# Optimization experiments

Hardware: AMD Instinct MI355X
Metric: run time of the kernel (lower is better)

## Reference

```python
"""Hybrid decoder block: parallel forgetting-attention (FoX) and MoBA block-sparse
attention branches read the same pre-RMSNorm input through one combined input
projection. Each branch has a SiLU gate path (Mamba-style widening), is projected
to D_MODEL, and the branches are merged by per-channel sigmoid gates computed from
the input, followed by one output projection and a residual add.

Inputs: x (BATCH, SEQ, D_MODEL) float32; per-layer parameters stacked on a
leading DEPTH axis. Output: (BATCH, SEQ, D_MODEL).
"""
import jax, jax.numpy as jnp
from jax import lax

D_MODEL = 1024
BATCH = 4
SEQ = 4096
DEPTH = 1

HEAD_DIM = 64
FOX_HEADS = 8
MOBA_HEADS = 8
FOX_WIDTH = FOX_HEADS * HEAD_DIM
MOBA_WIDTH = MOBA_HEADS * HEAD_DIM
ROPE_DIM = HEAD_DIM // 4
ROPE_THETA = 500000.0
FOX_Q_BLOCK = 128
FOX_FORGET_BIAS = 2.0
MOBA_BLOCK = 256
MOBA_TOPK = 3
MOBA_Q_CHUNK = 32
RMS_EPS = 1e-6
IN_SPLITS = (FOX_WIDTH, FOX_WIDTH, FOX_WIDTH, FOX_WIDTH,
             MOBA_WIDTH, MOBA_WIDTH, MOBA_WIDTH, MOBA_WIDTH,
             D_MODEL, D_MODEL, FOX_HEADS)
IN_WIDTH = 4 * FOX_WIDTH + 4 * MOBA_WIDTH + 2 * D_MODEL + FOX_HEADS


def rms_norm(x, g):
    xf = x.astype(jnp.float32)
    y = xf * lax.rsqrt(jnp.mean(xf * xf, axis=-1, keepdims=True) + RMS_EPS)
    return (y * g.astype(jnp.float32)).astype(x.dtype)


def split_cols(t, sizes):
    outs, off = [], 0
    for size in sizes:
        outs.append(t[..., off:off + size])
        off += size
    return outs


def to_heads(t, n_heads):
    b, s, _ = t.shape
    return t.reshape(b, s, n_heads, HEAD_DIM).transpose(0, 2, 1, 3)


def from_heads(t):
    b, h, s, d = t.shape
    return t.transpose(0, 2, 1, 3).reshape(b, s, h * d)


def partial_rope(t, positions):
    half = ROPE_DIM // 2
    inv_freq = ROPE_THETA ** (-jnp.arange(0, half, dtype=jnp.float32) * 2.0 / ROPE_DIM)
    ang = positions.astype(jnp.float32)[:, None] * inv_freq[None, :]
    cos, sin = jnp.cos(ang), jnp.sin(ang)
    tf = t.astype(jnp.float32)
    x1, x2, rest = tf[..., :half], tf[..., half:ROPE_DIM], tf[..., ROPE_DIM:]
    rot = jnp.concatenate([x1 * cos - x2 * sin, x2 * cos + x1 * sin, rest], axis=-1)
    return rot.astype(t.dtype)


def fox_attention(q, k, v, log_f):
    b, h, s, d = q.shape
    scale = d ** -0.5
    c = jnp.cumsum(log_f, axis=-1)
    kpos = jnp.arange(s)
    n_blocks = s // FOX_Q_BLOCK

    def one_block(i):
        start = i * FOX_Q_BLOCK
        qb = lax.dynamic_slice_in_dim(q, start, FOX_Q_BLOCK, axis=2)
        cb = lax.dynamic_slice_in_dim(c, start, FOX_Q_BLOCK, axis=2)
        logits = jnp.einsum("bhqd,bhkd->bhqk", qb, k).astype(jnp.float32) * scale
        logits = logits + cb[..., :, None] - c[..., None, :]
        qpos = start + jnp.arange(FOX_Q_BLOCK)
        logits = jnp.where(kpos[None, :] <= qpos[:, None], logits, -jnp.inf)
        p = jax.nn.softmax(logits, axis=-1)
        return jnp.einsum("bhqk,bhkd->bhqd", p.astype(v.dtype), v)

    out = lax.map(one_block, jnp.arange(n_blocks))
    return out.transpose(1, 2, 0, 3, 4).reshape(b, h, s, d)


def moba_attention(q, k, v):
    b, h, s, d = q.shape
    scale = d ** -0.5
    n_kb = -(-s // MOBA_BLOCK)
    s_pad = n_kb * MOBA_BLOCK
    pad = ((0, 0), (0, 0), (0, s_pad - s), (0, 0))
    q, k, v = jnp.pad(q, pad), jnp.pad(k, pad), jnp.pad(v, pad)
    kb = k.reshape(b, h, n_kb, MOBA_BLOCK, d)
    vb = v.reshape(b, h, n_kb, MOBA_BLOCK, d)
    k_mean = jnp.mean(kb.astype(jnp.float32), axis=3)
    n_sel = min(MOBA_TOPK, n_kb)
    blk_ids = jnp.arange(n_kb)
    b_ix = jnp.arange(b)[:, None, None, None]
    h_ix = jnp.arange(h)[None, :, None, None]
    n_chunks = s_pad // MOBA_Q_CHUNK

    def one_chunk(ci):
        start = ci * MOBA_Q_CHUNK
        own = start // MOBA_BLOCK
        qc = lax.dynamic_slice_in_dim(q, start, MOBA_Q_CHUNK, axis=2)
        gate = jnp.einsum("bhtd,bhnd->bhtn", qc.astype(jnp.float32), k_mean)
        gate = jnp.where(blk_ids < own, gate, -jnp.inf)
        _, sel = lax.top_k(gate, n_sel)
        valid = sel < own
        k_sel = kb[b_ix, h_ix, sel]
        v_sel = vb[b_ix, h_ix, sel]
        s_sel = jnp.einsum("bhtd,bhtnld->bhtnl", qc, k_sel).astype(jnp.float32) * scale
        s_sel = jnp.where(valid[..., None], s_sel, -jnp.inf)
        s_sel = s_sel.reshape(b, h, MOBA_Q_CHUNK, n_sel * MOBA_BLOCK)
        k_own = lax.dynamic_index_in_dim(kb, own, axis=2, keepdims=False)
        v_own = lax.dynamic_index_in_dim(vb, own, axis=2, keepdims=False)
        s_own = jnp.einsum("bhtd,bhld->bhtl", qc, k_own).astype(jnp.float32) * scale
        qpos = start + jnp.arange(MOBA_Q_CHUNK)
        kpos = own * MOBA_BLOCK + jnp.arange(MOBA_BLOCK)
        s_own = jnp.where(kpos[None, :] <= qpos[:, None], s_own, -jnp.inf)
        p = jax.nn.softmax(jnp.concatenate([s_sel, s_own], axis=-1), axis=-1).astype(v.dtype)
        p_sel = p[..., :n_sel * MOBA_BLOCK].reshape(b, h, MOBA_Q_CHUNK, n_sel, MOBA_BLOCK)
        p_own = p[..., n_sel * MOBA_BLOCK:]
        return (jnp.einsum("bhtnl,bhtnld->bhtd", p_sel, v_sel)
                + jnp.einsum("bhtl,bhld->bhtd", p_own, v_own))

    out = lax.map(one_chunk, jnp.arange(n_chunks))
    out = out.transpose(1, 2, 0, 3, 4).reshape(b, h, s_pad, d)
    return out[:, :, :s]


def setup_inputs(seed: int = 0) -> dict:
    key = jax.random.key(seed)
    ks = jax.random.split(key, 12)
    f32 = jnp.float32
    x = jax.random.normal(ks[0], (BATCH, SEQ, D_MODEL), f32)
    norm_g = 1.0 + 0.02 * jax.random.normal(ks[1], (DEPTH, D_MODEL), f32)
    w_in = jax.random.normal(ks[2], (DEPTH, D_MODEL, IN_WIDTH), f32) * D_MODEL ** -0.5
    b_f = FOX_FORGET_BIAS + 0.1 * jax.random.normal(ks[3], (DEPTH, FOX_HEADS), f32)
    b_gate = 0.02 * jax.random.normal(ks[4], (DEPTH, 2, D_MODEL), f32)
    fox_q_g = 1.0 + 0.02 * jax.random.normal(ks[5], (DEPTH, HEAD_DIM), f32)
    fox_k_g = 1.0 + 0.02 * jax.random.normal(ks[6], (DEPTH, HEAD_DIM), f32)
    moba_q_g = 1.0 + 0.02 * jax.random.normal(ks[7], (DEPTH, HEAD_DIM), f32)
    moba_k_g = 1.0 + 0.02 * jax.random.normal(ks[8], (DEPTH, HEAD_DIM), f32)
    w_fox = jax.random.normal(ks[9], (DEPTH, FOX_WIDTH, D_MODEL), f32) * FOX_WIDTH ** -0.5
    w_moba = jax.random.normal(ks[10], (DEPTH, MOBA_WIDTH, D_MODEL), f32) * MOBA_WIDTH ** -0.5
    w_out = jax.random.normal(ks[11], (DEPTH, D_MODEL, D_MODEL), f32) * D_MODEL ** -0.5
    return {"x": x, "norm_g": norm_g, "w_in": w_in, "b_f": b_f, "b_gate": b_gate,
            "fox_q_g": fox_q_g, "fox_k_g": fox_k_g, "moba_q_g": moba_q_g,
            "moba_k_g": moba_k_g, "w_fox": w_fox, "w_moba": w_moba, "w_out": w_out}


def reference(x, norm_g, w_in, b_f, b_gate, fox_q_g, fox_k_g, moba_q_g, moba_k_g,
              w_fox, w_moba, w_out):
    seq = x.shape[1]
    positions = jnp.arange(seq, dtype=jnp.int32)
    for layer in range(DEPTH):
        h = rms_norm(x, norm_g[layer])
        proj = h @ w_in[layer]
        fq, fk, fv, fz, mq, mk, mv, mz, ga, gb, fl = split_cols(proj, IN_SPLITS)
        q = rms_norm(to_heads(fq, FOX_HEADS), fox_q_g[layer])
        k = rms_norm(to_heads(fk, FOX_HEADS), fox_k_g[layer])
        v = to_heads(fv, FOX_HEADS)
        log_f = jax.nn.log_sigmoid((fl + b_f[layer]).astype(jnp.float32)).transpose(0, 2, 1)
        y_fox = from_heads(fox_attention(q, k, v, log_f)) * jax.nn.silu(fz)
        q = partial_rope(rms_norm(to_heads(mq, MOBA_HEADS), moba_q_g[layer]), positions)
        k = partial_rope(rms_norm(to_heads(mk, MOBA_HEADS), moba_k_g[layer]), positions)
        v = to_heads(mv, MOBA_HEADS)
        y_moba = from_heads(moba_attention(q, k, v)) * jax.nn.silu(mz)
        merged = (jax.nn.sigmoid(ga + b_gate[layer, 0]) * (y_fox @ w_fox[layer])
                  + jax.nn.sigmoid(gb + b_gate[layer, 1]) * (y_moba @ w_moba[layer]))
        x = x + merged @ w_out[layer]
    return x
```

## Files before the change

### kernel.hip

```cpp
#include <hip/hip_runtime.h>
#include <cstdio>
#include <cstdint>

#define LAS __attribute__((address_space(3)))
typedef _Float16 h16;
typedef _Float16 f16x8 __attribute__((ext_vector_type(8)));
typedef _Float16 f16x2 __attribute__((ext_vector_type(2)));
typedef float f32x2 __attribute__((ext_vector_type(2)));
typedef float f32x4 __attribute__((ext_vector_type(4)));
typedef float f32x16 __attribute__((ext_vector_type(16)));
typedef unsigned u32x4 __attribute__((ext_vector_type(4)));
typedef unsigned u32x2 __attribute__((ext_vector_type(2)));
typedef short s16x4 __attribute__((ext_vector_type(4)));

constexpr int BATCH = 4, SEQ = 4096, DM = 1024, NH = 8, HD = 64, M = BATCH * SEQ;
constexpr int IN_W = 6152, IN_WG = 6144;
constexpr float RMS_EPS = 1e-6f;
constexpr float LOG2E = 1.4426950408889634f;
constexpr float QSCALE = 0.125f * 1.4426950408889634f;
constexpr int NWAVES = 8;

constexpr size_t MiB = 1u << 20;
constexpr size_t WS_CTL = 0, CTL_ZERO_BYTES = 64 * 1024;
constexpr size_t WS_WIN = 2 * MiB;
constexpr size_t WS_WCAT = 14 * MiB;
constexpr size_t WS_WOUT = 16 * MiB;
constexpr size_t WS_ROPE = 18 * MiB;
constexpr size_t WS_LOGF = 19 * MiB;
constexpr size_t WS_CUM = 19 * MiB + 512 * 1024;
constexpr size_t WS_KMEAN = 20 * MiB;
constexpr size_t WS_GTAB = 21 * MiB;
constexpr size_t WS_IRS = 21 * MiB + 256 * 1024;
constexpr size_t WS_XN = 32 * MiB;
constexpr size_t WS_Y = 224 * MiB;
constexpr size_t WS_BUFS = 64 * MiB;
constexpr size_t BUF_ELEMS = (size_t)M * 512;
constexpr size_t WS_MERGED = 64 * MiB;
constexpr size_t WS_GA = 192 * MiB, WS_GB = 208 * MiB;
constexpr size_t WS_END = 256 * MiB;

constexpr int RING_BYTES = 131072;
constexpr int LDS_BYTES = 147456;

__device__ __forceinline__ int lane_fresh() { unsigned z; asm volatile("v_mov_b32 %0, 0" : "=v"(z)); return (int)__builtin_amdgcn_mbcnt_hi(~0u, __builtin_amdgcn_mbcnt_lo(~0u, z)); }

namespace pg8 {
constexpr int BM = 256, BK = 64, HALF = 128, HTB = HALF * BK * 2, STAGE_BYTES = 8 * HTB, NXCD = 8, WGM = 8;
__host__ __device__ __forceinline__ int lds_byte(int r, int c) { const int st = (r >> 4) * 2 + (c >> 5), rr = r & 15, cc = c & 31, ob = rr * 64 + cc * 2; return st * 1024 + (ob ^ (((ob >> 9) & 1) << 5)); }
__host__ __device__ __forceinline__ void stage_rc(int b, int& R, int& C) { const int st = b / 1024, sb = b % 1024, swz = sb ^ (((sb >> 9) & 1) << 5); R = (st >> 1) * 16 + swz / 64; C = (st & 1) * 32 + (swz % 64) / 2; }
__host__ __device__ __forceinline__ int perm32(int rho) { const int n = rho >> 4, i = rho & 15; return 8 * (i >> 2) + 4 * n + (i & 3); }

struct Unit { int pm, pn; };
struct Gemm { const h16* A; const h16* Bt; int M, N, K; };

__device__ __forceinline__ int lane_fresh_() { return lane_fresh(); }
struct StaticOrder {
    int nM, nN, nwg, G, c;
    __host__ __device__ void init(int M_, int N_, int G_, int c_) { nM = M_ / BM; nN = N_ / BM; nwg = nM * nN; G = G_; c = c_; }
    __host__ __device__ bool next(int i, Unit& u) const {
        const long L = (long)i * G + c; if (L >= nwg) return false;
        int wgid = (int)L; { const int q = nwg / NXCD, r = nwg % NXCD, xcd = wgid % NXCD, off = wgid / NXCD; wgid = (xcd < r ? xcd * (q + 1) : r * (q + 1) + (xcd - r) * q) + off; }
        const int nig = WGM * nN, gid = wgid / nig, fm = gid * WGM, gsz = (nM - fm) < WGM ? (nM - fm) : WGM;
        u.pm = fm + ((wgid % nig) % gsz); u.pn = (wgid % nig) / gsz; return true;
    }
};

struct OneTile { int pm, pn; __host__ __device__ bool next(int i, Unit& u) const { if (i != 0) return false; u.pm = pm; u.pn = pn; return true; } };
struct DealtOrder {
    StaticOrder s;
    __host__ __device__ bool next(int i, Unit& u) const { if (!s.next(i, u)) return false; if (u.pn < 16) u.pn = (int)((0xDFCEBA9875643210ull >> (4 * u.pn)) & 15ull); return true; }
};

__device__ __forceinline__ unsigned cvt_pk_f16(float lo, float hi) { f32x2 v = {lo, hi}; f16x2 h = __builtin_convertvector(v, f16x2); return __builtin_bit_cast(unsigned, h); }

template <class Epi, class Sched, bool ALIGN_EPI = false, bool PEEL = false>
__device__ __forceinline__ void gemm_phase(LAS unsigned char* lds, const Gemm g, const Sched& S, const Epi& E) {
    const int tid = threadIdx.x, wid = __builtin_amdgcn_readfirstlane(tid >> 6), lane = tid & 63, wr = wid >> 2, wc = wid & 3, fr = lane & 15, fq = lane >> 4;
    const int K = g.K, nt = K / BK;
    unsigned voffA[2], voffB[2];
#pragma unroll
    for (int i = 0; i < 2; ++i) { int R, C; stage_rc(tid * 16 + i * 8192, R, C); const int Rb = 64 * (R >> 5) + perm32(R & 31);
        voffA[i] = (unsigned)(R * K + C) * 2u; voffB[i] = (unsigned)(Rb * K + C) * 2u; }
    const size_t kstep = (size_t)(BK * 2);
    const size_t hstep = (size_t)HALF * K * 2;
    const size_t bstep = (size_t)32 * K * 2;
    const size_t tstep = 2 * hstep;
    const unsigned ldsw = (unsigned)wid * 1024u;
    const int aoff = lds_byte(wr * 64 + fr, fq * 8), boff = lds_byte(wc * 32 + fr, fq * 8);
#define PG8_SA(b, h) (((b) * 2 + (h)) * HTB)
#define PG8_SB(b, h) ((4 + (b) * 2 + (h)) * HTB)
#define PG8_STAGE(bufoff, gbase, voff) do { _Pragma("unroll") for (int _i = 0; _i < 2; ++_i) \
        __builtin_amdgcn_global_load_lds((const unsigned*)((const char*)(gbase) + (voff)[_i]), (LAS unsigned*)(lds + (bufoff) + ldsw + _i * 8192), 16, 0, 0); } while (0)
#define PG8_LDA(dst, b, h) do { _Pragma("unroll") for (int m = 0; m < 4; ++m) _Pragma("unroll") for (int k = 0; k < 2; ++k) dst[m][k] = *(const LAS f16x8*)(lds + PG8_SA(b, h) + aoff + m * 2048 + k * 1024); } while (0)
#define PG8_LDB(dst, b, h) do { _Pragma("unroll") for (int n = 0; n < 2; ++n) _Pragma("unroll") for (int k = 0; k < 2; ++k) dst[n][k] = *(const LAS f16x8*)(lds + PG8_SB(b, h) + boff + n * 2048 + k * 1024); } while (0)
#define PG8_MMA(ai, bj, At, Bt) do { __builtin_amdgcn_s_setprio(1); _Pragma("unroll") for (int m = 0; m < 4; ++m) _Pragma("unroll") for (int n = 0; n < 2; ++n) _Pragma("unroll") for (int k = 0; k < 2; ++k) \
        acc[ai][bj][m][n] = __builtin_amdgcn_mfma_f32_16x16x32_f16(Bt[n][k], At[m][k], acc[ai][bj][m][n], 0, 0, 0); __builtin_amdgcn_s_setprio(0); } while (0)
#define PG8_WAIT_V(n) asm volatile("s_waitcnt vmcnt(" #n ")" ::: "memory")
#define PG8_WAIT_L(n) asm volatile("s_waitcnt lgkmcnt(" #n ")" ::: "memory")
#define PG8_BAR __builtin_amdgcn_s_barrier()
#define PG8_SCHED __builtin_amdgcn_sched_barrier(0)
    Unit cur, nxt; int ui = 0;
    if (!S.next(0, cur)) return;
    f32x4 acc[2][2][4][2];
#pragma unroll
    for (int a = 0; a < 2; ++a)
#pragma unroll
        for (int b = 0; b < 2; ++b)
#pragma unroll
            for (int m = 0; m < 4; ++m)
#pragma unroll
                for (int n = 0; n < 2; ++n) acc[a][b][m][n] = (f32x4){0.f, 0.f, 0.f, 0.f};
    f16x8 At[4][2], B0[2][2], B1[2][2];
    const char* cA = (const char*)g.A + (size_t)cur.pm * tstep; const char* cB = (const char*)g.Bt + (size_t)cur.pn * tstep;
    PG8_STAGE(PG8_SB(0, 0), cB, voffB); PG8_STAGE(PG8_SB(0, 1), cB + bstep, voffB); PG8_STAGE(PG8_SA(0, 0), cA, voffA); PG8_STAGE(PG8_SA(0, 1), cA + hstep, voffA);
    if (wr == 1) PG8_BAR;
    PG8_WAIT_V(2); PG8_BAR;
    PG8_STAGE(PG8_SB(1, 0), cB + kstep, voffB); PG8_STAGE(PG8_SA(1, 0), cA + kstep, voffA); PG8_STAGE(PG8_SB(1, 1), cB + bstep + kstep, voffB);
    PG8_WAIT_V(6); PG8_BAR;
    for (;;) {
        const bool has_next = S.next(ui + 1, nxt);
        const char* nA = has_next ? (const char*)g.A + (size_t)nxt.pm * tstep : cA; const char* nB = has_next ? (const char*)g.Bt + (size_t)nxt.pn * tstep : cB;
        int t = 0;
        if constexpr (PEEL) if (ui > 0) {
            const bool last = (t == nt - 2);
            if constexpr (Epi::MID) { if (t == nt / 2) E.mid(acc, cur, wr, wc, fr, fq); }
            const char* a1 = cA + (size_t)(t + 1) * kstep;
            const char* a2 = last ? nA : cA + (size_t)(t + 2) * kstep; const char* b2 = last ? nB : cB + (size_t)(t + 2) * kstep;
            const char* a3 = a2 + kstep; const char* b3 = b2 + kstep;
            PG8_LDB(B0, 0, 0); PG8_LDB(B1, 0, 1); PG8_SCHED; PG8_LDA(At, 0, 0); PG8_STAGE(PG8_SA(1, 1), a1 + hstep, voffA);
            PG8_WAIT_L(0); PG8_BAR; PG8_MMA(0, 0, At, B0); PG8_MMA(0, 1, At, B1); PG8_BAR; PG8_SCHED;
            PG8_LDA(At, 0, 1); PG8_STAGE(PG8_SB(0, 0), b2, voffB); PG8_STAGE(PG8_SB(0, 1), b2 + bstep, voffB); PG8_STAGE(PG8_SA(0, 0), a2, voffA);
            PG8_WAIT_L(0); PG8_BAR; PG8_MMA(1, 0, At, B0); PG8_MMA(1, 1, At, B1); PG8_BAR; PG8_SCHED;
            PG8_LDB(B0, 1, 0); PG8_LDB(B1, 1, 1); PG8_SCHED; PG8_LDA(At, 1, 0); PG8_STAGE(PG8_SA(0, 1), a2 + hstep, voffA);
            PG8_WAIT_V(8); PG8_WAIT_L(0); PG8_BAR; PG8_MMA(0, 0, At, B0); PG8_MMA(0, 1, At, B1); PG8_BAR; PG8_SCHED;
            PG8_LDA(At, 1, 1); PG8_STAGE(PG8_SB(1, 0), b3, voffB); PG8_STAGE(PG8_SB(1, 1), b3 + bstep, voffB); PG8_STAGE(PG8_SA(1, 0), a3, voffA);
            PG8_WAIT_V(8); PG8_WAIT_L(0); PG8_BAR; PG8_MMA(1, 0, At, B0); PG8_MMA(1, 1, At, B1); PG8_BAR; PG8_SCHED;
            t = 2;
        }
        for (; t < nt; t += 2) {
            const bool last = (t == nt - 2);
            if constexpr (Epi::MID) { if (t == nt / 2) E.mid(acc, cur, wr, wc, fr, fq); }
            const char* a1 = cA + (size_t)(t + 1) * kstep;
            const char* a2 = last ? nA : cA + (size_t)(t + 2) * kstep; const char* b2 = last ? nB : cB + (size_t)(t + 2) * kstep;
            const char* a3 = a2 + kstep; const char* b3 = b2 + kstep;
            PG8_LDB(B0, 0, 0); PG8_LDB(B1, 0, 1); PG8_SCHED; PG8_LDA(At, 0, 0); PG8_STAGE(PG8_SA(1, 1), a1 + hstep, voffA);
            PG8_WAIT_V(8); PG8_WAIT_L(0); PG8_BAR; PG8_MMA(0, 0, At, B0); PG8_MMA(0, 1, At, B1); PG8_BAR; PG8_SCHED;
            PG8_LDA(At, 0, 1); PG8_STAGE(PG8_SB(0, 0), b2, voffB); PG8_STAGE(PG8_SB(0, 1), b2 + bstep, voffB); PG8_STAGE(PG8_SA(0, 0), a2, voffA);
            PG8_WAIT_V(8); PG8_WAIT_L(0); PG8_BAR; PG8_MMA(1, 0, At, B0); PG8_MMA(1, 1, At, B1); PG8_BAR; PG8_SCHED;
            PG8_LDB(B0, 1, 0); PG8_LDB(B1, 1, 1); PG8_SCHED; PG8_LDA(At, 1, 0); PG8_STAGE(PG8_SA(0, 1), a2 + hstep, voffA);
            PG8_WAIT_V(8); PG8_WAIT_L(0); PG8_BAR; PG8_MMA(0, 0, At, B0); PG8_MMA(0, 1, At, B1); PG8_BAR; PG8_SCHED;
            PG8_LDA(At, 1, 1); PG8_STAGE(PG8_SB(1, 0), b3, voffB); PG8_STAGE(PG8_SB(1, 1), b3 + bstep, voffB); PG8_STAGE(PG8_SA(1, 0), a3, voffA);
            PG8_WAIT_V(8); PG8_WAIT_L(0); PG8_BAR; PG8_MMA(1, 0, At, B0); PG8_MMA(1, 1, At, B1); PG8_BAR; PG8_SCHED;
        }
        if constexpr (ALIGN_EPI) { if (wr == 0) PG8_BAR; }
        if constexpr (PEEL) { if (has_next) PG8_WAIT_V(0); }
        E(acc, cur, wr, wc, fr, fq);
        if (!has_next) break;
#pragma unroll
        for (int a = 0; a < 2; ++a)
#pragma unroll
            for (int b = 0; b < 2; ++b)
#pragma unroll
                for (int m = 0; m < 4; ++m)
#pragma unroll
                    for (int n = 0; n < 2; ++n) acc[a][b][m][n] = (f32x4){0.f, 0.f, 0.f, 0.f};
        cur = nxt; cA = nA; cB = nB; ++ui;
        if constexpr (ALIGN_EPI) { if (wr == 1) PG8_BAR; }
    }
    PG8_WAIT_V(0);
    if constexpr (!ALIGN_EPI) { if (wr == 0) PG8_BAR; }
    PG8_BAR;
#undef PG8_SA
#undef PG8_SB
#undef PG8_STAGE
#undef PG8_LDA
#undef PG8_LDB
#undef PG8_MMA
#undef PG8_WAIT_V
#undef PG8_WAIT_L
#undef PG8_BAR
#undef PG8_SCHED
}

__device__ __forceinline__ float sigmoidf_(float v) { return __builtin_amdgcn_rcpf(1.0f + __builtin_amdgcn_exp2f(-v * LOG2E)); }

struct EpiInProj {
    static constexpr bool MID = false;
    h16* bufs; h16* ga; h16* gb; const float* gtab; const float* bgate; const float* rope; float* kmean;
    __device__ __forceinline__ void operator()(f32x4 (&acc)[2][2][4][2], const Unit& u, int wr, int wc, int fr, int fq) const {
        const int l_ = lane_fresh(); fr = l_ & 15; fq = l_ >> 4;
        const int pn = u.pn;
        if (pn >= 16) {
            const int which = pn >= 20; unsigned char* g = (unsigned char*)(which ? gb : ga);
            const int pnl = pn - (which ? 20 : 16), colbase = pnl * 256 + 64 * wc + 8 * fq;
            f32x4 bv[2][2];
#pragma unroll
            for (int bj = 0; bj < 2; ++bj)
#pragma unroll
                for (int n = 0; n < 2; ++n) bv[bj][n] = *(const f32x4*)(bgate + which * 1024 + colbase + 32 * bj + 4 * n) * (-LOG2E) - 7.994353436858858f;
            const float qfloor = which ? 1.0f : 0.0f;
#pragma unroll
            for (int ai = 0; ai < 2; ++ai)
#pragma unroll
                for (int m = 0; m < 4; ++m) { const size_t row = (size_t)u.pm * 256 + 128 * ai + 64 * wr + 16 * m + fr; u32x4 w;
#pragma unroll
                    for (int bj = 0; bj < 2; ++bj)
#pragma unroll
                        for (int n = 0; n < 2; ++n) { unsigned pk = 0u;
#pragma unroll
                            for (int e = 0; e < 4; ++e) { const float ex = __builtin_amdgcn_exp2f(__builtin_fmaf(acc[ai][bj][m][n][e], -LOG2E, bv[bj][n][e]));
                                const float q = fmaxf(__builtin_amdgcn_rcpf(ex + 1.0f / 255.0f), qfloor); pk = __builtin_amdgcn_cvt_pk_u8_f32(q, e, pk); }
                            w[2 * bj + n] = pk; }
                    *(u32x4*)(g + row * 1024 + pnl * 256 + 64 * wc + 16 * fq) = w; __builtin_amdgcn_sched_barrier(0); }
            return;
        }
        const int grp = pn >> 1, head = 4 * (pn & 1) + wc, b = u.pm >> 4, blk = u.pm & 15;
        const bool do_norm = (grp == 0) | (grp == 1) | (grp == 4) | (grp == 5), do_rope = (grp == 4) | (grp == 5), do_silu = (grp == 3) | (grp == 7), do_kmean = (grp == 5);
        h16* dst = bufs + (size_t)grp * BUF_ELEMS + ((size_t)(b * NH + head) * SEQ) * HD + 8 * fq;
        const int tbase = blk * 256 + 64 * wr + fr;
        f32x4 gs[2][2];
        if (do_norm) { const float* gp = gtab + 64 * ((grp & 1) + ((grp >> 2) << 1));
#pragma unroll
            for (int bj = 0; bj < 2; ++bj)
#pragma unroll
                for (int n = 0; n < 2; ++n) gs[bj][n] = *(const f32x4*)(gp + 32 * bj + 8 * fq + 4 * n); }
        f32x4 cs[2][2];
#pragma unroll
        for (int bj = 0; bj < 2; ++bj)
#pragma unroll
            for (int n = 0; n < 2; ++n) cs[bj][n] = (f32x4){0.f, 0.f, 0.f, 0.f};
#pragma unroll
        for (int ai = 0; ai < 2; ++ai)
#pragma unroll
            for (int m = 0; m < 4; ++m) {
                const int t = tbase + 128 * ai + 16 * m;
                f32x4 v[2][2];
#pragma unroll
                for (int bj = 0; bj < 2; ++bj)
#pragma unroll
                    for (int n = 0; n < 2; ++n) v[bj][n] = acc[ai][bj][m][n];
                if (do_norm) {
                    float ss = 0.f;
#pragma unroll
                    for (int bj = 0; bj < 2; ++bj)
#pragma unroll
                        for (int n = 0; n < 2; ++n) { const f32x4 x = v[bj][n]; ss += (x[0] * x[0] + x[1] * x[1]) + (x[2] * x[2] + x[3] * x[3]); }
                    { auto p16 = __builtin_amdgcn_permlane16_swap(__float_as_uint(ss), __float_as_uint(ss), false, false); ss = __uint_as_float(p16[0]) + __uint_as_float(p16[1]);
                      auto p32 = __builtin_amdgcn_permlane32_swap(__float_as_uint(ss), __float_as_uint(ss), false, false); ss = __uint_as_float(p32[0]) + __uint_as_float(p32[1]); }
                    const float rstd = __builtin_amdgcn_rsqf(ss + 64.0f * RMS_EPS);
#pragma unroll
                    for (int bj = 0; bj < 2; ++bj)
#pragma unroll
                        for (int n = 0; n < 2; ++n) v[bj][n] = v[bj][n] * rstd * gs[bj][n];
                }
                if (do_rope) {
                    f32x4 pr[2];
#pragma unroll
                    for (int n = 0; n < 2; ++n)
#pragma unroll
                        for (int e = 0; e < 4; ++e) pr[n][e] = __int_as_float(__builtin_amdgcn_ds_bpermute((l_ ^ 16) << 2, __float_as_int(v[0][n][e])));
                    if (fq < 2) {
#pragma unroll
                        for (int n = 0; n < 2; ++n) { const f32x4 c = *(const f32x4*)(rope + t * 8 + 4 * n), s = *(const f32x4*)(rope + SEQ * 8 + t * 8 + 4 * n);
                            v[0][n] = (fq == 0) ? (v[0][n] * c - pr[n] * s) : (v[0][n] * c + pr[n] * s); }
                    }
                }
                if (do_kmean) {
#pragma unroll
                    for (int bj = 0; bj < 2; ++bj)
#pragma unroll
                        for (int n = 0; n < 2; ++n) cs[bj][n] += v[bj][n];
                }
                if (do_silu) {
#pragma unroll
                    for (int bj = 0; bj < 2; ++bj)
#pragma unroll
                        for (int n = 0; n < 2; ++n)
#pragma unroll
                            for (int e = 0; e < 4; ++e) v[bj][n][e] = v[bj][n][e] * __builtin_amdgcn_rcpf(1.0f + __builtin_amdgcn_exp2f(v[bj][n][e]));
                }
#pragma unroll
                for (int bj = 0; bj < 2; ++bj) { u32x4 w; w.x = cvt_pk_f16(v[bj][0][0], v[bj][0][1]); w.y = cvt_pk_f16(v[bj][0][2], v[bj][0][3]); w.z = cvt_pk_f16(v[bj][1][0], v[bj][1][1]); w.w = cvt_pk_f16(v[bj][1][2], v[bj][1][3]);
                    *(u32x4*)(dst + (size_t)t * HD + 32 * bj) = w; }
            }
        if (do_kmean) {
#pragma unroll
            for (int bj = 0; bj < 2; ++bj)
#pragma unroll
                for (int n = 0; n < 2; ++n)
#pragma unroll
                    for (int e = 0; e < 4; ++e) { float s = cs[bj][n][e];
#define DPPF_(x, ctrl) __int_as_float(__builtin_amdgcn_update_dpp(0, __float_as_int(x), ctrl, 0xF, 0xF, true))
                        s += DPPF_(s, 0xB1); s += DPPF_(s, 0x4E); s += DPPF_(s, 0x141); s += DPPF_(s, 0x140);
#undef DPPF_
                        if (fr == 0) atomicAdd(kmean + ((size_t)(b * NH + head) * 16 + blk) * HD + 32 * bj + 8 * fq + 4 * n + e, s * (1.0f / 256.0f)); }
        }
    }
};

struct EpiMerge {
    static constexpr bool MID = true;
    const unsigned char* __restrict__ ga; const unsigned char* __restrict__ gb; h16* __restrict__ out;
#define GATE_B(w, bj, n, e) ((float)(((w)[2 * (bj) + (n)] >> (8 * (e))) & 255u))
    __device__ __forceinline__ void mid(f32x4 (&acc)[2][2][4][2], const Unit& u, int wr, int wc, int fr, int fq) const {
        { const int l_ = lane_fresh(); fr = l_ & 15; fq = l_ >> 4; }
        const int col0 = u.pn * 256 + 64 * wc + 16 * fq;
#pragma unroll
        for (int ai = 0; ai < 2; ++ai) {
            u32x4 a[4], bb[4];
#pragma unroll
            for (int m = 0; m < 4; ++m) { const size_t row = (size_t)u.pm * 256 + 128 * ai + 64 * wr + 16 * m + fr;
                a[m] = *(const u32x4*)(ga + row * 1024 + col0); bb[m] = *(const u32x4*)(gb + row * 1024 + col0); }
            asm volatile("" ::: "memory");
#pragma unroll
            for (int m = 0; m < 4; ++m)
#pragma unroll
                for (int bj = 0; bj < 2; ++bj)
#pragma unroll
                    for (int n = 0; n < 2; ++n)
#pragma unroll
                        for (int e = 0; e < 4; ++e) acc[ai][bj][m][n][e] *= GATE_B(a[m], bj, n, e) * __builtin_amdgcn_rcpf(GATE_B(bb[m], bj, n, e));
            asm volatile("" ::: "memory"); }
    }
    __device__ __forceinline__ void operator()(f32x4 (&acc)[2][2][4][2], const Unit& u, int wr, int wc, int fr, int fq) const {
        { const int l_ = lane_fresh(); fr = l_ & 15; fq = l_ >> 4; }
        const int col0 = u.pn * 256 + 64 * wc;
        u32x4 bb[2][4];
#pragma unroll
        for (int ai = 0; ai < 2; ++ai)
#pragma unroll
            for (int m = 0; m < 4; ++m) { const size_t row = (size_t)u.pm * 256 + 128 * ai + 64 * wr + 16 * m + fr; bb[ai][m] = *(const u32x4*)(gb + row * 1024 + col0 + 16 * fq); }
        asm volatile("" ::: "memory");
        const float sc = 1.0f / 255.0f;
#pragma unroll
        for (int ai = 0; ai < 2; ++ai)
#pragma unroll
            for (int m = 0; m < 4; ++m) { const size_t row = (size_t)u.pm * 256 + 128 * ai + 64 * wr + 16 * m + fr;
#pragma unroll
                for (int bj = 0; bj < 2; ++bj) { const f32x4 v0 = acc[ai][bj][m][0] * sc, v1 = acc[ai][bj][m][1] * sc; u32x4 w;
                    w.x = cvt_pk_f16(v0[0] * GATE_B(bb[ai][m], bj, 0, 0), v0[1] * GATE_B(bb[ai][m], bj, 0, 1)); w.y = cvt_pk_f16(v0[2] * GATE_B(bb[ai][m], bj, 0, 2), v0[3] * GATE_B(bb[ai][m], bj, 0, 3));
                    w.z = cvt_pk_f16(v1[0] * GATE_B(bb[ai][m], bj, 1, 0), v1[1] * GATE_B(bb[ai][m], bj, 1, 1)); w.w = cvt_pk_f16(v1[2] * GATE_B(bb[ai][m], bj, 1, 2), v1[3] * GATE_B(bb[ai][m], bj, 1, 3));
                    *(u32x4*)(out + row * 1024 + col0 + 8 * fq + 32 * bj) = w; } }
    }
#undef GATE_B
};

struct EpiOut {
    static constexpr bool MID = false;
    const float* __restrict__ x; float* __restrict__ out; const h16* __restrict__ xn; const float* __restrict__ irs; const float* __restrict__ ng;
    __device__ __forceinline__ void operator()(f32x4 (&acc)[2][2][4][2], const Unit& u, int wr, int wc, int fr, int fq) const {
        { const int l_ = lane_fresh(); fr = l_ & 15; fq = l_ >> 4; }
        const int col0 = u.pn * 256 + 64 * wc + 8 * fq;
        f32x4 ig[2][2]; bool bad = false;
#pragma unroll
        for (int bj = 0; bj < 2; ++bj)
#pragma unroll
            for (int n = 0; n < 2; ++n) { const f32x4 g = *(const f32x4*)(ng + col0 + 32 * bj + 4 * n);
#pragma unroll
                for (int e = 0; e < 4; ++e) { bad |= !(fabsf(g[e]) >= 0.00390625f); ig[bj][n][e] = __builtin_amdgcn_rcpf(g[e]); } }
        if (!__any(bad)) {
            u32x4 xh[2][4][2]; float rs[2][4];
#pragma unroll
            for (int ai = 0; ai < 2; ++ai)
#pragma unroll
                for (int m = 0; m < 4; ++m) { const size_t row = (size_t)u.pm * 256 + 128 * ai + 64 * wr + 16 * m + fr; rs[ai][m] = irs[row];
#pragma unroll
                    for (int bj = 0; bj < 2; ++bj) xh[ai][m][bj] = *(const u32x4*)(xn + row * 1024 + col0 + 32 * bj); }
            asm volatile("" ::: "memory");
#pragma unroll
            for (int ai = 0; ai < 2; ++ai)
#pragma unroll
                for (int m = 0; m < 4; ++m) { const size_t off = ((size_t)u.pm * 256 + 128 * ai + 64 * wr + 16 * m + fr) * 1024 + col0;
#pragma unroll
                    for (int bj = 0; bj < 2; ++bj) { const f16x8 hv = __builtin_bit_cast(f16x8, xh[ai][m][bj]);
#pragma unroll
                        for (int n = 0; n < 2; ++n) { f32x4 o;
#pragma unroll
                            for (int e = 0; e < 4; ++e) o[e] = __builtin_fmaf((float)hv[4 * n + e], rs[ai][m] * ig[bj][n][e], acc[ai][bj][m][n][e]);
                            *(f32x4*)(out + off + 32 * bj + 4 * n) = o; } } }
            asm volatile("" ::: "memory");
            return;
        }
#pragma unroll
        for (int ai = 0; ai < 2; ++ai) {
            f32x4 xv[4][2][2];
#pragma unroll
            for (int m = 0; m < 4; ++m) { const size_t off = ((size_t)u.pm * 256 + 128 * ai + 64 * wr + 16 * m + fr) * 1024 + col0;
#pragma unroll
                for (int bj = 0; bj < 2; ++bj)
#pragma unroll
                    for (int n = 0; n < 2; ++n) xv[m][bj][n] = *(const f32x4*)(x + off + 32 * bj + 4 * n); }
            asm volatile("" ::: "memory");
#pragma unroll
            for (int m = 0; m < 4; ++m) { const size_t off = ((size_t)u.pm * 256 + 128 * ai + 64 * wr + 16 * m + fr) * 1024 + col0;
#pragma unroll
                for (int bj = 0; bj < 2; ++bj)
#pragma unroll
                    for (int n = 0; n < 2; ++n) *(f32x4*)(out + off + 32 * bj + 4 * n) = xv[m][bj][n] + acc[ai][bj][m][n]; }
            asm volatile("" ::: "memory");
        }
    }
};
}

namespace fa {
constexpr int NW = 8, QBLK = 32, QB = 256, KVBLK = 64, PT = 64;
__device__ __forceinline__ int crow(int r, int hi) { return (r & 3) + 8 * (r >> 2) + 4 * hi; }
#define SBAR() __builtin_amdgcn_sched_barrier(0)
__device__ __forceinline__ void cmask(f32x16& p0, f32x16& p1, int jb, int qrel, int hi) {
    const float NEG = -INFINITY; int kb = 64 * jb + 4 * hi;
#pragma unroll
    for (int r = 0; r < 16; ++r) { int kv = kb + (r & 3) + 8 * (r >> 2); if (kv > qrel) p0[r] = NEG; if (kv + 32 > qrel) p1[r] = NEG; }
}
constexpr int NSLOT = 3, SLOTB = 8192;
constexpr int LDS_K = 0, LDS_V = NSLOT * SLOTB, LDS_WS = 2 * NSLOT * SLOTB, LDS_OST = LDS_WS + NW * 256 * 4, LDS_SEL = LDS_OST + NW * 4096, LDS_KM = LDS_SEL + 1024, LDS_END = LDS_KM + 4096;
__device__ __forceinline__ void glds16(const void* gsrc, unsigned lds_dst) { unsigned keep;
    asm volatile("s_mov_b32 %0, m0\n\ts_mov_b32 m0, %2\n\ts_nop 0\n\tglobal_load_lds_dwordx4 %1, off\n\ts_mov_b32 m0, %0" : "=&s"(keep) : "v"(gsrc), "s"(lds_dst) : "memory"); }
__device__ __forceinline__ void glds4(const void* gsrc, unsigned lds_dst) { unsigned keep;
    asm volatile("s_mov_b32 %0, m0\n\ts_mov_b32 m0, %2\n\ts_nop 0\n\tglobal_load_lds_dword %1, off\n\ts_mov_b32 m0, %0" : "=&s"(keep) : "v"(gsrc), "s"(lds_dst) : "memory"); }
__device__ __forceinline__ float max3f(float a, float b, float c) { float r; asm("v_max3_f32 %0, %1, %2, %3" : "=v"(r) : "v"(a), "v"(b), "v"(c)); return r; }
__device__ __forceinline__ float max2f(float a, float b) { float r; asm("v_max_f32_e32 %0, %1, %2" : "=v"(r) : "v"(a), "v"(b)); return r; }
__device__ __forceinline__ float fsub_s(float a, float b) { float r; asm("v_sub_f32_e32 %0, %1, %2" : "=v"(r) : "v"(a), "v"(b)); return r; }
__device__ __forceinline__ unsigned cvtpk_s(float lo, float hi) { f32x2 v = {lo, hi}; f16x2 b = __builtin_convertvector(v, f16x2); return __builtin_bit_cast(unsigned, b); }
#define WAIT_BAR(N) asm volatile("s_waitcnt vmcnt(" #N ") lgkmcnt(0)\n\ts_barrier" ::: "memory")
#define MFMA32(a, b, c) __builtin_amdgcn_mfma_f32_32x32x16_f16(a, b, c, 0, 0, 0)
typedef LAS const unsigned char* lds_cptr;
typedef short v4i16_t __attribute__((ext_vector_type(4)));
__device__ __forceinline__ void qkt(f32x16& p0, f32x16& p1, lds_cptr Kslot, const f16x8* qr, const f32x16& c0, const f32x16& c1, int r32, int hi) {
    lds_cptr kb = Kslot + hi * 1024 + r32 * 16;
#pragma unroll
    for (int d0 = 0; d0 < 4; ++d0) {
        const f16x8 b0 = *(const LAS f16x8*)(kb + d0 * 2048), b1 = *(const LAS f16x8*)(kb + d0 * 2048 + 512);
        if (d0 == 0) { p0 = MFMA32(b0, qr[0], c0); p1 = MFMA32(b1, qr[0], c1); }
        else { p0 = MFMA32(b0, qr[d0], p0); p1 = MFMA32(b1, qr[d0], p1); } }
}
__device__ __forceinline__ void kload8(f16x8* kf, lds_cptr kp) {
    kf[0] = *(const LAS f16x8*)(kp);        kf[1] = *(const LAS f16x8*)(kp + 512);
    kf[2] = *(const LAS f16x8*)(kp + 2048); kf[3] = *(const LAS f16x8*)(kp + 2560);
    kf[4] = *(const LAS f16x8*)(kp + 4096); kf[5] = *(const LAS f16x8*)(kp + 4608);
    kf[6] = *(const LAS f16x8*)(kp + 6144); kf[7] = *(const LAS f16x8*)(kp + 6656);
}
__device__ __forceinline__ void kload2(f16x8* kf, lds_cptr kp, int j) { kf[2 * j] = *(const LAS f16x8*)(kp + j * 2048); kf[2 * j + 1] = *(const LAS f16x8*)(kp + j * 2048 + 512); }
__device__ __forceinline__ s16x4 vtr(lds_cptr p) { return __builtin_bit_cast(s16x4, __builtin_amdgcn_ds_read_tr16_b64_v4i16((LAS v4i16_t*)p)); }
__device__ __forceinline__ float rowmax(const f32x16& p0, const f32x16& p1) {
    float a = max3f(p0[0], p0[1], p1[0]), b = max3f(p0[2], p0[3], p1[1]); a = max3f(a, p1[2], p1[3]);
#pragma unroll
    for (int r = 4; r < 16; r += 4) { a = max3f(a, p0[r], p0[r + 1]); b = max3f(b, p0[r + 2], p0[r + 3]); a = max3f(a, p1[r], p1[r + 1]); b = max3f(b, p1[r + 2], p1[r + 3]); }
    const float m = max2f(a, b);
    auto rr = __builtin_amdgcn_permlane32_swap(__float_as_uint(m), __float_as_uint(m), false, false);
    return max2f(__uint_as_float(rr[0]), __uint_as_float(rr[1]));
}
typedef short s16x8 __attribute__((ext_vector_type(8)));
#define F8(lo, hh) __builtin_bit_cast(f16x8, (s16x8){lo[0], lo[1], lo[2], lo[3], hh[0], hh[1], hh[2], hh[3]})
__device__ __forceinline__ void pv(f32x16* o, unsigned vb, f16x8 pa0, f16x8 pa1, f16x8 pa2, f16x8 pa3) {
#pragma unroll
    for (int d0 = 0; d0 < 2; ++d0) { s16x4 lo[4], hh[4];
#pragma unroll
        for (int ks = 0; ks < 4; ++ks) {
            asm volatile("ds_read_b64_tr_b16 %0,%1 offset:%c2" : "=&v"(lo[ks]) : "v"(vb), "i"(d0 * 4096 + ks * 1024) : "memory");
            asm volatile("ds_read_b64_tr_b16 %0,%1 offset:%c2" : "=&v"(hh[ks]) : "v"(vb), "i"(d0 * 4096 + ks * 1024 + 512) : "memory"); }
        asm volatile("s_waitcnt lgkmcnt(0)" ::: "memory"); SBAR();
        o[d0] = MFMA32(pa0, F8(lo[0], hh[0]), o[d0]);
        o[d0] = MFMA32(pa1, F8(lo[1], hh[1]), o[d0]);
        o[d0] = MFMA32(pa2, F8(lo[2], hh[2]), o[d0]);
        o[d0] = MFMA32(pa3, F8(lo[3], hh[3]), o[d0]);
    }
}

template <int TYPE, int THRL, bool FIXED>
__device__ __forceinline__ int attn_unit(LAS unsigned char* shm, int b, int h, int qb, const h16* Q, const h16* __restrict__ K, const h16* __restrict__ V, const h16* __restrict__ Zs, h16* Y,
                                         const float* __restrict__ cb2h, float cref2, int jstart, const float* __restrict__ kmeanh, float floor2,
                                         int rot0, const h16* nKt, const h16* nVt, const float* ncb1, int ntype) {
    int tid = threadIdx.x; asm volatile("" : "+v"(tid));
    const int lane = tid & 63, r32 = lane & 31, hi = lane >> 5; const int wid = __builtin_amdgcn_readfirstlane(tid >> 6);
    const size_t headoff = (size_t)(b * NH + h) * SEQ * HD; const int q0 = qb * QB;
    const h16* Qw = Q + headoff + (size_t)(q0 + wid * QBLK) * PT;
    const h16* Kh = K + headoff + (size_t)jstart * KVBLK * PT; const h16* Vh = V + headoff + (size_t)jstart * KVBLK * PT;
    const float* cbt = cb2h + jstart * KVBLK;
    const unsigned lds0 = (unsigned)(size_t)shm;
    LAS float* wsf = (LAS float*)(shm + LDS_WS) + wid * 256;
    unsigned selm = 0u;
    const h16* ksrc = Kh + (size_t)lane * PT + wid * 8;
    const h16* vsrc = Vh + (size_t)(16 * (wid & 3) + (lane >> 2)) * PT + (wid >> 2) * 32 + (lane & 3) * 8;
    const unsigned kdst = lds0 + LDS_K + wid * 1024, vdst = lds0 + LDS_V + wid * 1024;
#define DMA_K(t, slot) glds16(ksrc + (size_t)(t) * KVBLK * PT, (unsigned)__builtin_amdgcn_readfirstlane(kdst + (slot)))
#define DMA_V(t, slot) glds16(vsrc + (size_t)(t) * KVBLK * PT, (unsigned)__builtin_amdgcn_readfirstlane(vdst + (slot)))
#define DMA_B(t, line) glds4(cbt + (size_t)(t) * KVBLK + lane, (unsigned)__builtin_amdgcn_readfirstlane(lds0 + LDS_WS + wid * 1024 + 256 + (line) * 256))
    const unsigned vb0 = lds0 + LDS_V + ((lane >> 4) & 1) * 32 + (lane & 3) * 8 + (4 * hi + ((lane & 15) >> 2)) * 64;
    f16x8 kf[8];
    const lds_cptr kp0 = shm + LDS_K + hi * 1024 + r32 * 16; const lds_cptr vp0 = shm + LDS_V + ((lane >> 4) & 1) * 32 + (lane & 3) * 8 + (4 * hi + ((lane & 15) >> 2)) * 64;
    const int NT = (q0 + QB) / KVBLK - jstart;
#define NXTS(x) (((x) == (NSLOT - 1) * SLOTB) ? 0 : (x) + SLOTB)
    const int s0 = (rot0 < 0 ? 0 : rot0) * SLOTB, s1 = NXTS(s0), s2 = NXTS(s1);
    if (rot0 < 0) { DMA_K(0, s0); DMA_V(0, s0); DMA_K(1, s1); if (TYPE == 0) DMA_B(1, 1); }
    f16x8 qr[4];
#pragma unroll
    for (int d0 = 0; d0 < 4; ++d0) qr[d0] = *(const f16x8*)(Qw + (size_t)r32 * PT + d0 * 16 + hi * 8);
    if (TYPE == 1) {
        if (qb <= 3) selm = (2u << qb) - 1u;
        else {
            f32x16 gt = f32x16{};
#pragma unroll
            for (int d0 = 0; d0 < 4; ++d0) { const float* kp = kmeanh + (r32 & 15) * HD + 16 * d0 + 8 * hi; const f32x4 ka = *(const f32x4*)kp, kb = *(const f32x4*)(kp + 4);
                f16x8 kh, kl;
#pragma unroll
                for (int e = 0; e < 4; ++e) { const float va = (r32 < 16) ? ka[e] : 0.f, vb = (r32 < 16) ? kb[e] : 0.f; kh[e] = (h16)va; kh[4 + e] = (h16)vb; kl[e] = (h16)(va - (float)kh[e]); kl[4 + e] = (h16)(vb - (float)kh[4 + e]); }
                gt = MFMA32(kh, qr[d0], gt); gt = MFMA32(kl, qr[d0], gt); }
            float b0 = -INFINITY, b1 = -INFINITY, b2 = -INFINITY; int i0 = 0, i1 = 0, i2 = 0;
#pragma unroll
            for (int r = 0; r < 8; ++r) { const int n = (r & 3) + 8 * (r >> 2) + 4 * hi; const float gsum = (n < qb) ? gt[r] : -INFINITY;
                if (gsum > b0) { b2 = b1; i2 = i1; b1 = b0; i1 = i0; b0 = gsum; i0 = n; }
                else if (gsum > b1) { b2 = b1; i2 = i1; b1 = gsum; i1 = n; }
                else if (gsum > b2) { b2 = gsum; i2 = n; } }
            float c[6]; int ci[6];
            { auto r0 = __builtin_amdgcn_permlane32_swap(__float_as_uint(b0), __float_as_uint(b0), false, false); c[0] = __uint_as_float(r0[0]); c[3] = __uint_as_float(r0[1]);
              auto r1 = __builtin_amdgcn_permlane32_swap(__float_as_uint(b1), __float_as_uint(b1), false, false); c[1] = __uint_as_float(r1[0]); c[4] = __uint_as_float(r1[1]);
              auto r2 = __builtin_amdgcn_permlane32_swap(__float_as_uint(b2), __float_as_uint(b2), false, false); c[2] = __uint_as_float(r2[0]); c[5] = __uint_as_float(r2[1]);
              auto j0 = __builtin_amdgcn_permlane32_swap((unsigned)i0, (unsigned)i0, false, false); ci[0] = (int)j0[0]; ci[3] = (int)j0[1];
              auto j1 = __builtin_amdgcn_permlane32_swap((unsigned)i1, (unsigned)i1, false, false); ci[1] = (int)j1[0]; ci[4] = (int)j1[1];
              auto j2 = __builtin_amdgcn_permlane32_swap((unsigned)i2, (unsigned)i2, false, false); ci[2] = (int)j2[0]; ci[5] = (int)j2[1]; }
            float m0 = -INFINITY, m1 = -INFINITY, m2 = -INFINITY; int k0 = 0, k1 = 0, k2 = 0;
#pragma unroll
            for (int q = 0; q < 6; ++q) { const float gsum = c[q]; const int n = ci[q];
                if (gsum > m0 || (gsum == m0 && n < k0)) { m2 = m1; k2 = k1; m1 = m0; k1 = k0; m0 = gsum; k0 = n; }
                else if (gsum > m1 || (gsum == m1 && n < k1)) { m2 = m1; k2 = k1; m1 = gsum; k1 = n; }
                else if (gsum > m2 || (gsum == m2 && n < k2)) { m2 = gsum; k2 = n; } }
            selm = (1u << k0) | (1u << k1) | (1u << k2) | (1u << qb);
        }
    }
    float mhat = 0.f, l_reg = 0.f; f32x16 o[2]; o[0] = f32x16{}; o[1] = f32x16{};
    float nm = 0.f;
    f32x16 negm = f32x16{}; asm volatile("" : "+v"(negm));
#define NEGM_SET() do { _Pragma("unroll") for (int r = 0; r < 16; ++r) negm[r] = nm; asm volatile("" : "+v"(negm)); } while (0)
    float cm = 0.f;
    const int qrel = wid * QBLK + r32;
    f32x16 pA0, pA1, pB0, pB1;
    if (TYPE == 0) {
#pragma unroll
        for (int g4 = 0; g4 < 4; ++g4) { const f32x4 c0 = *(const f32x4*)(cbt + 8 * g4 + 4 * hi), c1 = *(const f32x4*)(cbt + 32 + 8 * g4 + 4 * hi);
#pragma unroll
            for (int e = 0; e < 4; ++e) { pA0[4 * g4 + e] = c0[e] + cref2; pA1[4 * g4 + e] = c1[e] + cref2; } }
    }
#define CMASK(P0, P1, t) do { int jb_ = (t) - (NT - 4); if (jb_ >= 0) cmask(P0, P1, jb_, qrel, hi); } while (0)
    bool resc = false;
    bool cur_sel = true;
    if (TYPE == 1) { cur_sel = (selm & 1u) != 0u; nm = cur_sel ? 0.f : -INFINITY;
#pragma unroll
        for (int r = 0; r < 16; ++r) { pA0[r] = nm; pA1[r] = nm; } }
#define RESC() do { if (resc) { asm volatile("s_waitcnt lgkmcnt(0)" ::: "memory"); \
      _Pragma("unroll") for (int d_ = 0; d_ < 2; ++d_) _Pragma("unroll") for (int r = 0; r < 16; ++r) o[d_][r] *= wsf[crow(r, hi)]; } } while (0)
    int sl_prev = s0, sl_cur = s0, sl_next = s1;
#define ROT() do { sl_prev = sl_cur; sl_cur = sl_next; sl_next = (sl_next == (NSLOT - 1) * SLOTB) ? 0 : sl_next + SLOTB; } while (0)
    if (rot0 < 0) DMA_K(2, s2);
    WAIT_BAR(3);
    qkt(pA0, pA1, shm + LDS_K + s0, qr, pA0, pA1, r32, hi);
    asm volatile("s_nop 15\n\ts_nop 7" : "+v"(pA0), "+v"(pA1)); CMASK(pA0, pA1, 0);
    { resc = false;
      const float dl = FIXED ? (-floor2 - 15.0f) : (TYPE == 0) ? (cref2 + cbt[(q0 - jstart * KVBLK) + wid * QBLK + r32]) : fmaxf(rowmax(pA0, pA1), floor2); mhat = dl;
#pragma unroll
      for (int r = 0; r < 16; ++r) { pA0[r] = fsub_s(pA0[r], dl); pA1[r] = fsub_s(pA1[r], dl); }
      if (TYPE == 0) cm = cref2 - mhat;
      else { nm = cur_sel ? -mhat : -INFINITY; NEGM_SET(); }
#pragma unroll
      for (int r = 0; r < 16; ++r) pA0[r] = __builtin_amdgcn_exp2f(pA0[r]); }
#pragma unroll
    for (int r = 0; r < 16; ++r) pA1[r] = __builtin_amdgcn_exp2f(pA1[r]);
    WAIT_BAR(0);
    DMA_K(3, s0); DMA_V(1, s1);
    ROT();
    kload8(kf, kp0 + sl_cur);
    WAIT_BAR(2);
    s16x4 vlo[8], vhi[8]; u32x4 pw0, pw1, pw2, pw3;
#define PKW(P, B) cvtpk_s(P[B], P[B + 1])
#define PAF(k) __builtin_bit_cast(f16x8, pw##k)
#define VFR(i) F8(vlo[i], vhi[i])
#define PIN(x) asm volatile("" : "+v"(x))
#define MX3(a, b, c) __builtin_fmaxf(__builtin_fmaxf((a), (b)), (c))
#define GAPA(MF, A0, A1, A2, A3, W0, W1, PW) do { MF; sacc += A0; sacc += A1; sacc += A2; sacc += A3; PIN(sacc); W0; W1; PIN(PW); SBAR(); } while (0)
#define EX(v) __builtin_amdgcn_exp2f(v)
#define GAPB(MF, X, B) do { MF; X[B] = EX(X[B]); X[B + 1] = EX(X[B + 1]); X[B + 2] = EX(X[B + 2]); X[B + 3] = EX(X[B + 3]); PIN(X); SBAR(); } while (0)
#define VRD(i) do { vlo[i] = vtr(vp_ + (((i) >> 2) * 4096 + ((i) & 3) * 1024)); vhi[i] = vtr(vp_ + (((i) >> 2) * 4096 + ((i) & 3) * 1024 + 512)); } while (0)
#define KRD(G, j) do { if (G) { kload2(kf, kp0 + sl_next, j); SBAR(); } } while (0)
#define CINIT(C0, C1, t, GB, LN) do { \
    if (TYPE == 0) { \
        _Pragma("unroll") for (int g4 = 0; g4 < 4; ++g4) { const f32x4 c0_ = *(const LAS f32x4*)(wsf + 64 + (LN) * 64 + 8 * g4 + 4 * hi), c1_ = *(const LAS f32x4*)(wsf + 96 + (LN) * 64 + 8 * g4 + 4 * hi); \
            _Pragma("unroll") for (int e = 0; e < 4; ++e) { C0[4 * g4 + e] = c0_[e] + cm; C1[4 * g4 + e] = c1_[e] + cm; } } \
        if (GB) { DMA_B((t) + 1, 1 - (LN)); } \
    } else { \
        if ((((t) + jstart) & 3) == 0) { const int jb2_ = ((t) + jstart) >> 2; cur_sel = ((selm >> jb2_) & 1u) != 0u; nm = cur_sel ? -mhat : -INFINITY; NEGM_SET(); } \
    } } while (0)
#define STEP(C0, C1, P0, P1, t, GK, GV, GL, LN) do { SBAR(); \
    CINIT(C0, C1, t, GL, LN); SBAR(); \
    const lds_cptr vp_ = vp0 + sl_prev; \
    VRD(0); SBAR(); float sacc = (P0[0] + P0[1]); __builtin_amdgcn_s_setprio(1);   \
    if (TYPE == 0) { \
    GAPA(C0 = MFMA32(kf[0], qr[0], C0), P0[2], P0[3], P0[4], P0[5],     pw0[0] = PKW(P0, 0), pw0[1] = PKW(P0, 2), pw0); \
    VRD(4); SBAR(); GAPA(C1 = MFMA32(kf[1], qr[0], C1), P0[6], P0[7], P0[8], P0[9],     pw0[2] = PKW(P0, 4), pw0[3] = PKW(P0, 6), pw0); \
    } else { \
    GAPA(C0 = MFMA32(kf[0], qr[0], negm), P0[2], P0[3], P0[4], P0[5],     pw0[0] = PKW(P0, 0), pw0[1] = PKW(P0, 2), pw0); \
    VRD(4); SBAR(); GAPA(C1 = MFMA32(kf[1], qr[0], negm), P0[6], P0[7], P0[8], P0[9],     pw0[2] = PKW(P0, 4), pw0[3] = PKW(P0, 6), pw0); \
    } \
    VRD(1); SBAR(); GAPA(C0 = MFMA32(kf[2], qr[1], C0),   P0[10], P0[11], P0[12], P0[13], pw1[0] = PKW(P0, 8), pw1[1] = PKW(P0, 10), pw1); \
    VRD(5); SBAR(); GAPA(C1 = MFMA32(kf[3], qr[1], C1),   P0[14], P0[15], P1[0], P1[1],   pw1[2] = PKW(P0, 12), pw1[3] = PKW(P0, 14), pw1); \
    VRD(2); SBAR(); GAPA(C0 = MFMA32(kf[4], qr[2], C0),   P1[2], P1[3], P1[4], P1[5],     pw2[0] = PKW(P1, 0), pw2[1] = PKW(P1, 2), pw2); \
    VRD(6); SBAR(); GAPA(C1 = MFMA32(kf[5], qr[2], C1),   P1[6], P1[7], P1[8], P1[9],     pw2[2] = PKW(P1, 4), pw2[3] = PKW(P1, 6), pw2); \
    VRD(3); SBAR(); GAPA(C0 = MFMA32(kf[6], qr[3], C0),   P1[10], P1[11], P1[12], P1[13], pw3[0] = PKW(P1, 8), pw3[1] = PKW(P1, 10), pw3); \
    VRD(7); SBAR(); GAPA(C1 = MFMA32(kf[7], qr[3], C1),   P1[14], P1[15], 0.f, 0.f,       pw3[2] = PKW(P1, 12), pw3[3] = PKW(P1, 14), pw3); \
    __builtin_amdgcn_s_setprio(0); l_reg += sacc; \
    if (GK) { DMA_K((t) + 3, sl_cur); } if (GV) { DMA_V((t) + 1, sl_next); } \
    CMASK(C0, C1, t); \
    resc = false; \
      \
    if (!FIXED && (TYPE != 0 || __any(floor2 + wsf[64 + (LN) * 64 + 63] + cm > (float)THRL))) { float a = MX3(C0[0], C0[1], C1[0]), b_ = MX3(C0[2], C0[3], C1[1]); a = MX3(a, C1[2], C1[3]); \
      _Pragma("unroll") for (int r = 4; r < 16; r += 4) { a = MX3(a, C0[r], C0[r + 1]); b_ = MX3(b_, C0[r + 2], C0[r + 3]); a = MX3(a, C1[r], C1[r + 1]); b_ = MX3(b_, C1[r + 2], C1[r + 3]); } \
      float rm = __builtin_fmaxf(a, b_); { auto rr = __builtin_amdgcn_permlane32_swap(__float_as_uint(rm), __float_as_uint(rm), false, false); rm = __builtin_fmaxf(__uint_as_float(rr[0]), __uint_as_float(rr[1])); } \
      resc = false; \
      if (__builtin_expect(__any(rm > (float)THRL), 0)) { const float dl = __builtin_fmaxf(rm, 0.f); mhat += dl; \
        _Pragma("unroll") for (int r = 0; r < 16; ++r) { C0[r] -= dl; C1[r] -= dl; } \
        if (TYPE == 0) cm = cref2 - mhat; \
        else { nm = cur_sel ? -mhat : -INFINITY; NEGM_SET(); } \
        const float f = __builtin_amdgcn_exp2f(-dl); l_reg *= f; if (hi == 0) wsf[r32] = f; resc = true; } } \
    SBAR(); __builtin_amdgcn_s_setprio(1); \
    GAPB(o[0] = MFMA32(PAF(0), VFR(0), o[0]), C0, 0); \
    GAPB(o[1] = MFMA32(PAF(0), VFR(4), o[1]), C0, 4); \
    KRD(GL, 0); GAPB(o[0] = MFMA32(PAF(1), VFR(1), o[0]), C0, 8); \
    KRD(GL, 1); GAPB(o[1] = MFMA32(PAF(1), VFR(5), o[1]), C0, 12); \
    KRD(GL, 2); GAPB(o[0] = MFMA32(PAF(2), VFR(2), o[0]), C1, 0); \
    KRD(GL, 3); GAPB(o[1] = MFMA32(PAF(2), VFR(6), o[1]), C1, 4); \
    GAPB(o[0] = MFMA32(PAF(3), VFR(3), o[0]), C1, 8); \
    GAPB(o[1] = MFMA32(PAF(3), VFR(7), o[1]), C1, 12); __builtin_amdgcn_s_setprio(0); \
    } while (0)
    int t = 1;
#undef CMASK
#define CMASK(P0, P1, t) do { } while (0)
    for (; t + 5 < NT; t += 2) {
        STEP(pB0, pB1, pA0, pA1, t, true, true, true, 1);     WAIT_BAR(2); RESC(); ROT();
        STEP(pA0, pA1, pB0, pB1, t + 1, true, true, true, 0); WAIT_BAR(2); RESC(); ROT();
    }
#undef CMASK
#define CMASK(P0, P1, t) do { int jb_ = (t) - (NT - 4); if (jb_ >= 0) cmask(P0, P1, jb_, qrel, hi); } while (0)
#define ENDW(tt) do { if ((tt) + 3 < NT) { WAIT_BAR(2); } else if ((tt) + 2 < NT) { WAIT_BAR(1); } else { WAIT_BAR(0); } } while (0)
    for (; t + 1 < NT; t += 2) {
        STEP(pB0, pB1, pA0, pA1, t, (t + 3 < NT), (t + 1 < NT), (t + 1 < NT), 1);         ENDW(t);     RESC(); ROT();
        STEP(pA0, pA1, pB0, pB1, t + 1, (t + 4 < NT), (t + 2 < NT), (t + 2 < NT), 0);     ENDW(t + 1); RESC(); ROT();
    }
    STEP(pB0, pB1, pA0, pA1, NT - 1, false, false, false, 1); RESC();
    u32x4 zq0, zq1, zq2, zq3; int rotn = -1;
    { const h16* Zw_ = Zs + headoff + (size_t)(q0 + wid * QBLK + (lane >> 3)) * PT + (lane & 7) * 8;
      asm volatile("global_load_dwordx4 %0, %1, off" : "=v"(zq0) : "v"(Zw_) : "memory");
      asm volatile("global_load_dwordx4 %0, %1, off" : "=v"(zq1) : "v"(Zw_ + 8 * PT) : "memory");
      asm volatile("global_load_dwordx4 %0, %1, off" : "=v"(zq2) : "v"(Zw_ + 16 * PT) : "memory");
      asm volatile("global_load_dwordx4 %0, %1, off" : "=v"(zq3) : "v"(Zw_ + 24 * PT) : "memory"); }
    if (ntype >= 0) { rotn = sl_next / SLOTB; const int a0 = sl_next, a1 = NXTS(a0), a2 = NXTS(a1);
        const h16* nks = nKt + (size_t)lane * PT + wid * 8; const h16* nvs = nVt + (size_t)(16 * (wid & 3) + (lane >> 2)) * PT + (wid >> 2) * 32 + (lane & 3) * 8;
        glds16(nks, (unsigned)__builtin_amdgcn_readfirstlane(kdst + a0)); glds16(nvs, (unsigned)__builtin_amdgcn_readfirstlane(vdst + a0));
        glds16(nks + (size_t)KVBLK * PT, (unsigned)__builtin_amdgcn_readfirstlane(kdst + a1));
        if (ntype == 0) glds4(ncb1 + lane, (unsigned)__builtin_amdgcn_readfirstlane(lds0 + LDS_WS + wid * 1024 + 256 + 256));
        glds16(nks + (size_t)2 * KVBLK * PT, (unsigned)__builtin_amdgcn_readfirstlane(kdst + a2)); }
    { float sacc = pB0[0] + pB0[1];
#pragma unroll
      for (int r = 2; r < 16; ++r) sacc += pB0[r];
#pragma unroll
      for (int r = 0; r < 16; ++r) sacc += pB1[r];
      l_reg += sacc;
      pw0 = (u32x4){PKW(pB0, 0), PKW(pB0, 2), PKW(pB0, 4), PKW(pB0, 6)}; pw1 = (u32x4){PKW(pB0, 8), PKW(pB0, 10), PKW(pB0, 12), PKW(pB0, 14)};
      pw2 = (u32x4){PKW(pB1, 0), PKW(pB1, 2), PKW(pB1, 4), PKW(pB1, 6)}; pw3 = (u32x4){PKW(pB1, 8), PKW(pB1, 10), PKW(pB1, 12), PKW(pB1, 14)};
      SBAR(); pv(o, vb0 + sl_cur, PAF(0), PAF(1), PAF(2), PAF(3)); }
#undef PKW
#undef PAF
#undef VFR
#undef PIN
#undef MX3
#undef GAPA
#undef GAPB
#undef EX
#undef VRD
#undef KRD
#undef STEP
#undef ENDW
#undef CINIT
    { auto rr = __builtin_amdgcn_permlane32_swap(__float_as_uint(l_reg), __float_as_uint(l_reg), false, false); l_reg = __uint_as_float(rr[0]) + __uint_as_float(rr[1]); }
    if (hi == 0) wsf[32 + r32] = l_reg; asm volatile("s_waitcnt lgkmcnt(0)" ::: "memory");
    float rli[16];
#pragma unroll
    for (int r = 0; r < 16; ++r) rli[r] = __builtin_amdgcn_rcpf(wsf[32 + crow(r, hi)] * -LOG2E);
    { LAS h16* stg = (LAS h16*)(shm + LDS_OST) + wid * 2048;
      int le = lane; asm volatile("" : "+v"(le));
      const int r32e = le & 31, hie = le >> 5;
#pragma unroll
      for (int r = 0; r < 16; ++r) { const int orow = crow(r, hie);
#pragma unroll
          for (int d0 = 0; d0 < 2; ++d0) stg[orow * 64 + d0 * 32 + r32e] = (h16)(o[d0][r] * rli[r]); }
      asm volatile("s_waitcnt lgkmcnt(0)" ::: "memory");
      h16* Yw = Y + ((size_t)b * SEQ + q0 + wid * QBLK) * 1024 + TYPE * 512 + h * HD;
      if (ntype == 0) asm volatile("s_waitcnt vmcnt(5)" : "+v"(zq0), "+v"(zq1), "+v"(zq2), "+v"(zq3) :: "memory");
      else if (ntype == 1) asm volatile("s_waitcnt vmcnt(4)" : "+v"(zq0), "+v"(zq1), "+v"(zq2), "+v"(zq3) :: "memory");
      else asm volatile("s_waitcnt vmcnt(0)" : "+v"(zq0), "+v"(zq1), "+v"(zq2), "+v"(zq3) :: "memory");
      f16x8 zq[4] = {__builtin_bit_cast(f16x8, zq0), __builtin_bit_cast(f16x8, zq1), __builtin_bit_cast(f16x8, zq2), __builtin_bit_cast(f16x8, zq3)};
#pragma unroll
      for (int i = 0; i < 4; ++i) { const int row = i * 8 + (le >> 3), ch = le & 7; const f16x8 ov = *(const LAS f16x8*)(stg + row * 64 + ch * 8);
          const f16x8 zv = zq[i];
          u32x4 w; w.x = cvtpk_s((float)ov[0] * (float)zv[0], (float)ov[1] * (float)zv[1]); w.y = cvtpk_s((float)ov[2] * (float)zv[2], (float)ov[3] * (float)zv[3]);
          w.z = cvtpk_s((float)ov[4] * (float)zv[4], (float)ov[5] * (float)zv[5]); w.w = cvtpk_s((float)ov[6] * (float)zv[6], (float)ov[7] * (float)zv[7]);
          *(u32x4*)(Yw + (size_t)row * 1024 + ch * 8) = w; } }
    asm volatile("s_waitcnt lgkmcnt(0)\n\ts_barrier" ::: "memory");
    return rotn;
#undef NXTS
#undef NEGM_SET
#undef DMA_K
#undef DMA_V
#undef DMA_B
#undef CMASK
#undef RESC
#undef ROT
}
#undef SBAR
#undef WAIT_BAR
#undef MFMA32
#undef F8
}

#define GAS __attribute__((address_space(1)))
typedef GAS unsigned gu32;
#define RLX_AGENT __ATOMIC_RELAXED, __HIP_MEMORY_SCOPE_AGENT
#define XB_TMO      128
#define XB_XCNT(j)  (256  + 64 * (j))
#define XB_XSUB(j)  (1280 + 64 * (j))
#define XB_XGEN(j)  (2304 + 64 * (j))
#define XB_TOP      3328
#define XB_TOPGEN   3392
#define XCD_BAR_WORDS 3456
#define XB_SPIN_CAP (1u << 18)

__device__ __forceinline__ unsigned xb_ld(unsigned* p)              { return __hip_atomic_load(p, __ATOMIC_RELAXED, __HIP_MEMORY_SCOPE_AGENT); }
__device__ __forceinline__ unsigned xb_add(unsigned* p, unsigned v) { return __hip_atomic_fetch_add(p, v, __ATOMIC_RELAXED, __HIP_MEMORY_SCOPE_AGENT); }
__device__ __forceinline__ unsigned xb_xcc_id() { return (unsigned)__builtin_amdgcn_s_getreg((3 << 11) | 20) & 0xFu; }
#define XB_SPIN(cond, bar) do { unsigned _sp = 0; while (cond) { __builtin_amdgcn_s_sleep(1); \
    if ((++_sp & 255u) == 0u) { if (xb_ld(&(bar)[XB_TMO])) break; if (_sp > XB_SPIN_CAP) { atomicAdd(&(bar)[XB_TMO], 1u); break; } } } } while (0)

struct XcdBarrier {
    unsigned* bar; unsigned x;
    volatile LAS unsigned* st;
};

__device__ __forceinline__ XcdBarrier xcd_barrier_post(unsigned* bar, volatile LAS unsigned* st) {
    XcdBarrier b; b.bar = bar; b.x = xb_xcc_id(); b.st = st;
    if (threadIdx.x == 0) st[4] = xb_add(&bar[XB_XCNT(b.x)], 1u) + 1u;
    return b;
}
__device__ __forceinline__ void xcd_barrier_complete(unsigned* bar, unsigned x, unsigned& nloc, unsigned& nx, unsigned& uni) {
    const unsigned G = gridDim.x * gridDim.y * gridDim.z;
    unsigned sum, cnt, mine, full, sp = 0u;
    for (;;) {
        sum = 0u; cnt = 0u; mine = 0u; full = 0u;
#pragma unroll
        for (unsigned j = 0; j < 16; ++j) { const unsigned c = xb_ld(&bar[XB_XCNT(j)]); sum += c; cnt += (c > 0u) ? 1u : 0u; mine = (j == x) ? c : mine; full += (j < 8u && c == 32u) ? 1u : 0u; }
        if (sum == G) break;
        __builtin_amdgcn_s_sleep(1);
        if ((++sp & 255u) == 0u) { if (xb_ld(&bar[XB_TMO])) break; if (sp > XB_SPIN_CAP) { atomicAdd(&bar[XB_TMO], 1u); break; } }
    }
    nloc = mine > 0u ? mine : 1u; nx = cnt > 0u ? cnt : 1u;
    uni = (sum == G && G == 256u && full == 8u) ? 1u : 2u;
}

__device__ __forceinline__ void xcd_barrier(const XcdBarrier& b) {
    asm volatile("s_waitcnt vmcnt(0)" ::: "memory");
    __syncthreads();
    if (threadIdx.x == 0) {
        unsigned* bar = b.bar;
        __builtin_amdgcn_s_waitcnt(0);
        unsigned nloc = b.st[0], nx = b.st[1];
        if (nloc == 0u) { unsigned uni; xcd_barrier_complete(bar, b.x, nloc, nx, uni); b.st[0] = nloc; b.st[1] = nx; b.st[2] = uni; }
        const unsigned old = xb_add(&bar[XB_XSUB(b.x)], 1u);
        const unsigned gen = old / nloc;
        if (old + 1u == (gen + 1u) * nloc) {
            __builtin_amdgcn_fence(__ATOMIC_RELEASE, "agent");
            asm volatile("s_waitcnt vmcnt(0)" ::: "memory");
            const unsigned og = xb_add(&bar[XB_TOP], 1u);
            const unsigned tg = og / nx;
            if (og + 1u == (tg + 1u) * nx) xb_add(&bar[XB_TOPGEN], 1u);
            else XB_SPIN(xb_ld(&bar[XB_TOPGEN]) == tg, bar);
            __builtin_amdgcn_fence(__ATOMIC_ACQUIRE, "agent");
            xb_add(&bar[XB_XGEN(b.x)], 1u);
            asm volatile("s_waitcnt vmcnt(0)" ::: "memory");
        } else {
            XB_SPIN(xb_ld(&bar[XB_XGEN(b.x)]) == gen, bar);
            __builtin_amdgcn_fence(__ATOMIC_ACQUIRE, "agent");
            asm volatile("s_waitcnt vmcnt(0)" ::: "memory");
        }
    }
    __syncthreads();
}

__device__ __forceinline__ float wave_sum(float v) {
#pragma unroll
    for (int o = 1; o < 64; o <<= 1) v += __shfl_xor(v, o);
    return v;
}
template <bool ZSC = false>
__device__ __forceinline__ void p0_transpose_item(const float* W, int ldw, h16* WT, int ldt, int nblk, LAS float* scr, int item, int lane) {
    const int kb = item / nblk, nb = item % nblk, k0 = 64 * kb, n0 = 32 * nb;
    const float wsc = (ZSC && n0 < 4096 && (((n0 >> 9) & 3) == 3)) ? -LOG2E : 1.0f;
#pragma unroll 8
    for (int i = 0; i < 32; ++i) { const int kk = 2 * i + (lane >> 5); scr[kk * 33 + (lane & 31)] = W[(size_t)(k0 + kk) * ldw + n0 + (lane & 31)] * wsc; }
    asm volatile("s_waitcnt lgkmcnt(0)" ::: "memory");
    const int c = lane & 7;
#pragma unroll
    for (int j = 0; j < 4; ++j) { const int n = (lane >> 3) + 8 * j; const LAS float* s = scr + (8 * c) * 33 + n;
        u32x4 o; o.x = pg8::cvt_pk_f16(s[0 * 33], s[1 * 33]); o.y = pg8::cvt_pk_f16(s[2 * 33], s[3 * 33]); o.z = pg8::cvt_pk_f16(s[4 * 33], s[5 * 33]); o.w = pg8::cvt_pk_f16(s[6 * 33], s[7 * 33]);
        *(u32x4*)(WT + (size_t)(n0 + n) * ldt + k0 + 8 * c) = o; }
    asm volatile("s_waitcnt lgkmcnt(0)" ::: "memory");
}
__device__ __forceinline__ void sincos_d(double a, double& s, double& c) {
    const double kq = rint(a * 0.63661977236758134308);
    double r = fma(-kq, 1.57079632679489655800e+00, a); r = fma(-kq, 6.12323399573676603587e-17, r);
    const int q = ((int)kq) & 3; const double r2 = r * r;
    const double sp = r * (1.0 + r2 * (-1.0 / 6 + r2 * (1.0 / 120 + r2 * (-1.0 / 5040 + r2 * (1.0 / 362880 + r2 * (-1.0 / 39916800 + r2 * (1.0 / 6227020800.0 + r2 * (-1.0 / 1307674368000.0))))))));
    const double cp = 1.0 + r2 * (-0.5 + r2 * (1.0 / 24 + r2 * (-1.0 / 720 + r2 * (1.0 / 40320 + r2 * (-1.0 / 3628800 + r2 * (1.0 / 479001600 + r2 * (-1.0 / 87178291200.0 + r2 * (1.0 / 20922789888000.0))))))));
    s = (q == 0) ? sp : (q == 1) ? cp : (q == 2) ? -sp : -cp;
    c = (q == 0) ? cp : (q == 1) ? -sp : (q == 2) ? -cp : sp;
}

#define XPREF 1
struct Args { const float* in[12]; float* out; unsigned char* ws; int ph_lo, ph_hi; };

__global__ void __launch_bounds__(NWAVES * 64, 2) fwd(Args args) {
    extern __shared__ __attribute__((aligned(16))) unsigned char lds_raw[];
    LAS unsigned char* lds = (LAS unsigned char*)lds_raw;
    const int tid = threadIdx.x, lane = tid & 63, wave = __builtin_amdgcn_readfirstlane(tid >> 6);
    const int G = gridDim.x; const int bx = blockIdx.x; const int vcu = (G % 8 == 0) ? (bx % 8) * (G / 8) + bx / 8 : bx;
    unsigned char* ws = args.ws;
    volatile LAS unsigned* MISC = (volatile LAS unsigned*)(lds + RING_BYTES);
    if (tid < 32) MISC[tid] = 0u;
    __syncthreads();
    XcdBarrier bar = xcd_barrier_post((unsigned*)(ws + WS_CTL) + 1024, MISC + 8);
    const float* x = args.in[0]; const float* norm_g = args.in[1]; const float* w_in = args.in[2]; const float* b_f = args.in[3]; const float* b_gate = args.in[4];
    const float* w_fox = args.in[9]; const float* w_moba = args.in[10]; const float* w_out = args.in[11];
    h16* Win_t = (h16*)(ws + WS_WIN); h16* Wcat_t = (h16*)(ws + WS_WCAT); h16* Wout_t = (h16*)(ws + WS_WOUT);
    float* rope = (float*)(ws + WS_ROPE); float* logf_ = (float*)(ws + WS_LOGF); float* cum = (float*)(ws + WS_CUM); float* kmean = (float*)(ws + WS_KMEAN); float* gtab = (float*)(ws + WS_GTAB);
    h16* XN = (h16*)(ws + WS_XN); h16* Y = (h16*)(ws + WS_Y); h16* bufs = (h16*)(ws + WS_BUFS); h16* MERGED = (h16*)(ws + WS_MERGED);
    h16* GA = (h16*)(ws + WS_GA); h16* GB = (h16*)(ws + WS_GB); float* irs = (float*)(ws + WS_IRS);
    const int lo = args.ph_lo, hi_ = args.ph_hi;
#define IN(k) (lo <= (k) && (k) < hi_)
#define GRID_BAR(k) do { if (IN(k) && IN((k) + 1)) xcd_barrier(bar); } while (0)

    if (IN(0)) {
        LAS float* scr = (LAS float*)(lds + wave * 16384);
        const int gw = vcu * NWAVES + wave, NGW = G * NWAVES;
        constexpr int I_IN = (DM / 64) * (IN_WG / 32), I_F = (512 / 64) * (DM / 32), I_O = (DM / 64) * (DM / 32);
        constexpr int NITEMS = I_IN + 2 * I_F + I_O;
        for (int it = gw; it < NITEMS; it += NGW) {
            int r = it;
            if (r < I_IN) { p0_transpose_item<true>(w_in, IN_W, Win_t, DM, IN_WG / 32, scr, r, lane); continue; } r -= I_IN;
            if (r < I_F) { p0_transpose_item(w_fox, DM, Wcat_t, DM, DM / 32, scr, r, lane); continue; } r -= I_F;
            if (r < I_F) { p0_transpose_item(w_moba, DM, Wcat_t + 512, DM, DM / 32, scr, r, lane); continue; } r -= I_F;
            p0_transpose_item(w_out, DM, Wout_t, DM, DM / 32, scr, r, lane);
        }
        { const int gid = bx * 512 + tid;
          if (gid < BATCH * NH * 16 * HD) kmean[gid] = 0.f;
          if (gid < 256) { const int wch = gid >> 6; const float* src = args.in[5 + wch]; gtab[gid] = src[gid & 63] * (((wch & 1) == 0) ? 8.0f * QSCALE : 8.0f); }
          if (gid < SEQ * 8) { const int pos = gid >> 3, i = gid & 7;
              const float invf = (i == 0) ? 1.0f : (i == 1) ? 0.1939227432012558f : (i == 2) ? 0.03760603070259094f : (i == 3) ? 0.007292664609849453f : (i == 4) ? 0.0014142135623842478f
                               : (i == 5) ? 0.00027424818836152554f : (i == 6) ? 5.3182957344688475e-05f : 1.0313385246263351e-05f;
              const float ang = (float)pos * invf; double s, c; sincos_d((double)ang, s, c); rope[gid] = (float)c; rope[SEQ * 8 + gid] = (float)s; } }
        __syncthreads();
        { LAS f32x4* gwl = (LAS f32x4*)lds;
          for (int i = tid; i < DM * 2; i += NWAVES * 64) { const int k = i >> 1, hf = i & 1; gwl[i] = *(const f32x4*)(w_in + (size_t)k * IN_W + IN_WG + 4 * hf) * norm_g[k]; } }
        __syncthreads();
        f32x4 gv[4]; f32x4 gw0[4][4], gw1[4][4];
#pragma unroll
        for (int j = 0; j < 4; ++j) { gv[j] = *(const f32x4*)(norm_g + 256 * j + 4 * lane);
#pragma unroll
            for (int e = 0; e < 4; ++e) { const LAS f32x4* wp = (const LAS f32x4*)lds + (256 * j + 4 * lane + e) * 2; gw0[j][e] = wp[0]; gw1[j][e] = wp[1]; } }
        const int hsel = (lane >> 3) & 7;
        const float bfl = b_f[((lane >> 5) & 1) * 4 + ((lane >> 4) & 1) * 2 + ((lane >> 3) & 1)];
        f32x4 v[4];
        if (gw < M) {
#pragma unroll
            for (int j = 0; j < 4; ++j) v[j] = ((const f32x4*)(x + (size_t)gw * DM) + lane)[64 * j]; }
        for (int m = gw; m < M; m += NGW) {
            f32x4 nv[4];
            const int mn = (m + NGW < M) ? m + NGW : m;
#pragma unroll
            for (int j = 0; j < 4; ++j) nv[j] = ((const f32x4*)(x + (size_t)mn * DM) + lane)[64 * j];
            float ss = 0.f; f32x4 d0 = {0.f, 0.f, 0.f, 0.f}, d1 = {0.f, 0.f, 0.f, 0.f};
#pragma unroll
            for (int j = 0; j < 4; ++j) { ss += (v[j].x * v[j].x + v[j].y * v[j].y) + (v[j].z * v[j].z + v[j].w * v[j].w);
#pragma unroll
                for (int e = 0; e < 4; ++e) { d0 += gw0[j][e] * v[j][e]; d1 += gw1[j][e] * v[j][e]; } }
            ss = wave_sum(ss);
            const float rvar = sqrtf(ss * (1.0f / DM) + RMS_EPS); const float rstd = 1.0f / rvar;
            if (lane == 0) irs[m] = rvar;
            f32x4 a4; { const bool up = (lane & 32) != 0; const f32x4 keep = up ? d1 : d0, send = up ? d0 : d1;
#pragma unroll
                for (int e = 0; e < 4; ++e) a4[e] = keep[e] + __shfl_xor(send[e], 32); }
            f32x2 a2; { const bool up = (lane & 16) != 0; const f32x2 keep = up ? (f32x2){a4[2], a4[3]} : (f32x2){a4[0], a4[1]}, send = up ? (f32x2){a4[0], a4[1]} : (f32x2){a4[2], a4[3]};
                a2[0] = keep[0] + __shfl_xor(send[0], 16); a2[1] = keep[1] + __shfl_xor(send[1], 16); }
            float a1; { const bool up = (lane & 8) != 0; const float keep = up ? a2[1] : a2[0], send = up ? a2[0] : a2[1]; a1 = keep + __shfl_xor(send, 8); }
            a1 += __shfl_xor(a1, 4); a1 += __shfl_xor(a1, 2); a1 += __shfl_xor(a1, 1);
            if ((lane & 7) == 0) { const float z = a1 * rstd + bfl; const float lf = fminf(z, 0.f) - log1pf(expf(-fabsf(z)));
                const int bb = m >> 12, t = m & 4095; const int hd = ((lane >> 5) & 1) * 4 + ((lane >> 4) & 1) * 2 + ((lane >> 3) & 1); logf_[(size_t)(bb * NH + hd) * SEQ + t] = lf; }
            u32x2* o8 = (u32x2*)(XN + (size_t)m * DM) + lane;
#pragma unroll
            for (int j = 0; j < 4; ++j) { const f32x4 hv = v[j] * rstd * gv[j]; u32x2 w; w.x = pg8::cvt_pk_f16(hv[0], hv[1]); w.y = pg8::cvt_pk_f16(hv[2], hv[3]); o8[64 * j] = w; }
#pragma unroll
            for (int j = 0; j < 4; ++j) v[j] = nv[j];
        }
        (void)hsel;
        __syncthreads();
    }

    GRID_BAR(0);

    if (IN(1)) {
        if (bx < BATCH * NH) {
            const float* lf = logf_ + (size_t)bx * SEQ + tid * 8; const f32x4 a = *(const f32x4*)lf, b4 = *(const f32x4*)(lf + 4);
            double pre[8]; double s = 0.0; const float vv[8] = {a[0], a[1], a[2], a[3], b4[0], b4[1], b4[2], b4[3]};
#pragma unroll
            for (int i = 0; i < 8; ++i) { s += (double)vv[i]; pre[i] = s; }
            double incl = s;
#pragma unroll
            for (int o = 1; o < 64; o <<= 1) { const double t = __shfl_up(incl, o); if (lane >= o) incl += t; }
            LAS double* wt = (LAS double*)lds;
            if (lane == 63) wt[wave] = incl;
            __syncthreads();
            double off = incl - s;
            for (int w = 0; w < wave; ++w) off += wt[w];
            float* cp = cum + (size_t)bx * SEQ + tid * 8;
            const double nl2e = -1.4426950408889634;
            *(f32x4*)cp = (f32x4){(float)((off + pre[0]) * nl2e), (float)((off + pre[1]) * nl2e), (float)((off + pre[2]) * nl2e), (float)((off + pre[3]) * nl2e)};
            *(f32x4*)(cp + 4) = (f32x4){(float)((off + pre[4]) * nl2e), (float)((off + pre[5]) * nl2e), (float)((off + pre[6]) * nl2e), (float)((off + pre[7]) * nl2e)};
            __syncthreads();
        }
        pg8::Gemm g{XN, Win_t, M, IN_WG, DM}; pg8::DealtOrder S; S.s.init(M, IN_WG, G, bx);
        pg8::EpiInProj E{bufs, GA, GB, gtab, b_gate, rope, kmean};
        pg8::gemm_phase<pg8::EpiInProj, pg8::DealtOrder, true, true>(lds, g, S, E);
    }

    GRID_BAR(1);

    if (IN(2)) {
        const int vcu2 = ((MISC[10] == 1u) && (MISC[12] != 0u) && G == 256) ? (int)bar.x * 32 + ((int)MISC[12] - 1) : vcu;
        const int bh = vcu2 >> 3, s = vcu2 & 7, b = bh >> 3, h = bh & 7;
        if (G == 256) {
            const float* cb2h = cum + (size_t)bh * SEQ;
            float gq = fabsf(gtab[lane]) * (0.125f / QSCALE), gk = fabsf(gtab[64 + lane]) * 0.125f, mq = fabsf(gtab[128 + lane]) * (0.125f / QSCALE), mk = fabsf(gtab[192 + lane]) * 0.125f;
#pragma unroll
            for (int o = 1; o < 64; o <<= 1) { gq = fmaxf(gq, __shfl_xor(gq, o)); gk = fmaxf(gk, __shfl_xor(gk, o)); mq = fmaxf(mq, __shfl_xor(mq, o)); mk = fmaxf(mk, __shfl_xor(mk, o)); }
            const float lmax2f = 8.0f * gq * gk * LOG2E * 1.02f, lmax2m = 8.0f * mq * mk * LOG2E * 1.02f;
            const int qbA = s, qbB = 15 - s; int jsA, jsB;
            { const float ceA = (lane < 4 * qbA + 4) ? cb2h[64 * lane + 63] : 0.f, ceB = (lane < 4 * qbB + 4) ? cb2h[64 * lane + 63] : 0.f, cuA = cb2h[256 * qbA], cuB = cb2h[256 * qbB];
              const unsigned long long bA = __ballot((lane < 4 * qbA + 4) && ((ceA - cuA) + 2.0f * lmax2f >= -34.0f)), bB = __ballot((lane < 4 * qbB + 4) && ((ceB - cuB) + 2.0f * lmax2f >= -34.0f));
              jsA = __builtin_amdgcn_readfirstlane(bA ? (int)__builtin_ctzll(bA) : 0) & ~1; if (jsA > 4 * qbA) jsA = 4 * qbA;
              jsB = __builtin_amdgcn_readfirstlane(bB ? (int)__builtin_ctzll(bB) : 0) & ~1; if (jsB > 4 * qbB) jsB = 4 * qbB; }
            const size_t hoff = (size_t)bh * SEQ * HD;
            const h16 *FQ = bufs, *FK = bufs + BUF_ELEMS, *FV = bufs + 2 * BUF_ELEMS, *FZ = bufs + 3 * BUF_ELEMS, *MQ = bufs + 4 * BUF_ELEMS, *MK = bufs + 5 * BUF_ELEMS, *MV = bufs + 6 * BUF_ELEMS, *MZ = bufs + 7 * BUF_ELEMS;
            const float* kmh = kmean + (size_t)bh * 16 * HD;
            int rot = -1;
            rot = fa::attn_unit<0, 8, false>(lds, b, h, qbA, FQ, FK, FV, FZ, Y, cb2h, -cb2h[256 * qbA + 255], jsA, nullptr, lmax2f, rot,
                                             FK + hoff + (size_t)jsB * 64 * HD, FV + hoff + (size_t)jsB * 64 * HD, cb2h + jsB * 64 + 64, 0);
            rot = fa::attn_unit<0, 8, false>(lds, b, h, qbB, FQ, FK, FV, FZ, Y, cb2h, -cb2h[256 * qbB + 255], jsB, nullptr, lmax2f, rot, MK + hoff, MV + hoff, nullptr, 1);
            if (lmax2m <= 14.0f) {
                rot = fa::attn_unit<1, 8, true>(lds, b, h, qbA, MQ, MK, MV, MZ, Y, nullptr, 0.f, 0, kmh, -lmax2m, rot, MK + hoff, MV + hoff, nullptr, 1);
                (void)fa::attn_unit<1, 8, true>(lds, b, h, qbB, MQ, MK, MV, MZ, Y, nullptr, 0.f, 0, kmh, -lmax2m, rot, nullptr, nullptr, nullptr, -1);
            } else {
                rot = fa::attn_unit<1, 8, false>(lds, b, h, qbA, MQ, MK, MV, MZ, Y, nullptr, 0.f, 0, kmh, -lmax2m, rot, MK + hoff, MV + hoff, nullptr, 1);
                (void)fa::attn_unit<1, 8, false>(lds, b, h, qbB, MQ, MK, MV, MZ, Y, nullptr, 0.f, 0, kmh, -lmax2m, rot, nullptr, nullptr, nullptr, -1);
            }
        }
    }

    GRID_BAR(2);

    const bool uni = (MISC[10] == 1u) && (MISC[12] != 0u) && G == 256;
    pg8::OneTile T34;
    if (uni) { const int rk = (int)MISC[12] - 1; T34.pm = 8 * (int)bar.x + (rk & 7); T34.pn = rk >> 3; }
    else { pg8::StaticOrder S; S.init(M, DM, G, bx); pg8::Unit u0; u0.pm = 0; u0.pn = 0; (void)S.next(0, u0); T34.pm = u0.pm; T34.pn = u0.pn; }

    if (IN(3)) {
        pg8::Gemm g{Y, Wcat_t, M, DM, DM};
        pg8::EpiMerge E{(const unsigned char*)GA, (const unsigned char*)GB, MERGED};
        pg8::gemm_phase<pg8::EpiMerge, pg8::OneTile, false>(lds, g, T34, E);
    }

    GRID_BAR(3);

    if (IN(4)) {
        pg8::Gemm g{MERGED, Wout_t, M, DM, DM};
        pg8::EpiOut E{x, args.out, XN, irs, norm_g};
        pg8::gemm_phase<pg8::EpiOut, pg8::OneTile, false>(lds, g, T34, E);
    }
#undef IN
#undef GRID_BAR
}

extern "C" void kernel_launch(void* const* d_in, const int* in_sizes, int n_in, void* d_out, int out_size, void* d_ws, size_t ws_size, hipStream_t stream) {
    static int grid = 0;
    if (grid == 0) {
        if (n_in != 12 || in_sizes[0] != M * DM || out_size != M * DM || ws_size < WS_END) { fprintf(stderr, "kernel_launch: unexpected shapes (n_in %d, in0 %d, out %d, ws %zu)\n", n_in, n_in > 0 ? in_sizes[0] : -1, out_size, ws_size); grid = -1; return; }
        if (hipFuncSetAttribute((const void*)fwd, hipFuncAttributeMaxDynamicSharedMemorySize, LDS_BYTES) != hipSuccess) { fprintf(stderr, "kernel_launch: hipFuncSetAttribute failed\n"); grid = -1; return; }
        int dev = 0, cus = 0, per_cu = 0; (void)hipGetDevice(&dev); (void)hipDeviceGetAttribute(&cus, hipDeviceAttributeMultiprocessorCount, dev);
        if (hipOccupancyMaxActiveBlocksPerMultiprocessor(&per_cu, (const void*)fwd, NWAVES * 64, LDS_BYTES) != hipSuccess || per_cu < 1) { fprintf(stderr, "kernel_launch: occupancy query says %d blocks per CU\n", per_cu); grid = -1; return; }
        grid = cus;
        if (grid != 256) fprintf(stderr, "kernel_launch: %d CUs (built for 256)\n", grid);
    }
    if (grid < 0) return;
    Args a{};
    for (int i = 0; i < 12; ++i) a.in[i] = (const float*)d_in[i];
    a.out = (float*)d_out; a.ws = (unsigned char*)d_ws; a.ph_lo = 0; a.ph_hi = 5;
    if (hipMemsetAsync((char*)d_ws + WS_CTL, 0, CTL_ZERO_BYTES, stream) != hipSuccess) { fprintf(stderr, "kernel_launch: hipMemsetAsync failed\n"); return; }
    hipLaunchKernelGGL(fwd, dim3(grid), dim3(NWAVES * 64), LDS_BYTES, stream, a);
    const hipError_t e = hipPeekAtLastError();
    if (e != hipSuccess) fprintf(stderr, "kernel_launch: launch failed: %s (grid %d)\n", hipGetErrorString(e), grid);
}
```

Measured before the change: 445.9 us.

## Overlap cumsum with in-proj GEMM, replace final grid barrier with row flags, reorder attention

Moves the forget-gate cumsum into the in-projection GEMM prologue so it overlaps the first tile loads. Replaces the grid barrier between the merge GEMM and the output GEMM with per-row-block counters, so each output tile waits only for its four producer tiles. Reorders the attention units so MoBA runs before FoX, prefetches kmean and cumsum boundaries into LDS, and precomputes the gate max values in phase 0. It also adds nontemporal loads, DPP/permlane reductions, a fast log-sigmoid, a coalesced weight transpose and cheaper barrier fences. The weaker fences and flag-based sync add memory-ordering risk.

```diff
diff --git a/kernel.hip b/kernel.hip
--- a/kernel.hip
+++ b/kernel.hip
@@ -73,8 +73,30 @@
 
 __device__ __forceinline__ unsigned cvt_pk_f16(float lo, float hi) { f32x2 v = {lo, hi}; f16x2 h = __builtin_convertvector(v, f16x2); return __builtin_bit_cast(unsigned, h); }
 
-template <class Epi, class Sched, bool ALIGN_EPI = false, bool PEEL = false>
-__device__ __forceinline__ void gemm_phase(LAS unsigned char* lds, const Gemm g, const Sched& S, const Epi& E) {
+struct NoPre { __device__ __forceinline__ void operator()() const {} };
+struct CumsumPre { const float* logf_; float* cum; int bx; LAS unsigned char* lds;
+    __device__ __forceinline__ void operator()() const { const int tid = threadIdx.x, lane = tid & 63, wave = __builtin_amdgcn_readfirstlane(tid >> 6);
+        if (bx < BATCH * NH) {
+            const float* lf = logf_ + (size_t)bx * SEQ + tid * 8; const f32x4 a = *(const f32x4*)lf, b4 = *(const f32x4*)(lf + 4);
+            double pre[8]; double s = 0.0; const float vv[8] = {a[0], a[1], a[2], a[3], b4[0], b4[1], b4[2], b4[3]};
+#pragma unroll
+            for (int i = 0; i < 8; ++i) { s += (double)vv[i]; pre[i] = s; }
+            double incl = s;
+#pragma unroll
+            for (int o = 1; o < 64; o <<= 1) { const double t = __shfl_up(incl, o); if (lane >= o) incl += t; }
+            LAS double* wt = (LAS double*)(lds + RING_BYTES + 2048);
+            if (lane == 63) wt[wave] = incl;
+            __syncthreads();
+            double off = incl - s;
+            for (int w = 0; w < wave; ++w) off += wt[w];
+            float* cp = cum + (size_t)bx * SEQ + tid * 8;
+            const double nl2e = -1.4426950408889634;
+            *(f32x4*)cp = (f32x4){(float)((off + pre[0]) * nl2e), (float)((off + pre[1]) * nl2e), (float)((off + pre[2]) * nl2e), (float)((off + pre[3]) * nl2e)};
+            *(f32x4*)(cp + 4) = (f32x4){(float)((off + pre[4]) * nl2e), (float)((off + pre[5]) * nl2e), (float)((off + pre[6]) * nl2e), (float)((off + pre[7]) * nl2e)};
+        }
+    } };
+template <class Epi, class Sched, bool ALIGN_EPI = false, bool PEEL = false, int AUXA = 0, class Pre = NoPre, class Mid = NoPre>
+__device__ __forceinline__ void gemm_phase(LAS unsigned char* lds, const Gemm g, const Sched& S, const Epi& E, const Pre pre = Pre(), const Mid mid = Mid()) {
     const int tid = threadIdx.x, wid = __builtin_amdgcn_readfirstlane(tid >> 6), lane = tid & 63, wr = wid >> 2, wc = wid & 3, fr = lane & 15, fq = lane >> 4;
     const int K = g.K, nt = K / BK;
     unsigned voffA[2], voffB[2];
@@ -89,8 +111,9 @@
     const int aoff = lds_byte(wr * 64 + fr, fq * 8), boff = lds_byte(wc * 32 + fr, fq * 8);
 #define PG8_SA(b, h) (((b) * 2 + (h)) * HTB)
 #define PG8_SB(b, h) ((4 + (b) * 2 + (h)) * HTB)
-#define PG8_STAGE(bufoff, gbase, voff) do { _Pragma("unroll") for (int _i = 0; _i < 2; ++_i) \
-        __builtin_amdgcn_global_load_lds((const unsigned*)((const char*)(gbase) + (voff)[_i]), (LAS unsigned*)(lds + (bufoff) + ldsw + _i * 8192), 16, 0, 0); } while (0)
+#define PG8_STAGE(bufoff, gbase, voff) do { _Pragma("unroll") for (int _i = 0; _i < 2; ++_i) { \
+        if ((bufoff) < 4 * HTB) __builtin_amdgcn_global_load_lds((const unsigned*)((const char*)(gbase) + (voff)[_i]), (LAS unsigned*)(lds + (bufoff) + ldsw + _i * 8192), 16, 0, AUXA); \
+        else __builtin_amdgcn_global_load_lds((const unsigned*)((const char*)(gbase) + (voff)[_i]), (LAS unsigned*)(lds + (bufoff) + ldsw + _i * 8192), 16, 0, 0); } } while (0)
 #define PG8_LDA(dst, b, h) do { _Pragma("unroll") for (int m = 0; m < 4; ++m) _Pragma("unroll") for (int k = 0; k < 2; ++k) dst[m][k] = *(const LAS f16x8*)(lds + PG8_SA(b, h) + aoff + m * 2048 + k * 1024); } while (0)
 #define PG8_LDB(dst, b, h) do { _Pragma("unroll") for (int n = 0; n < 2; ++n) _Pragma("unroll") for (int k = 0; k < 2; ++k) dst[n][k] = *(const LAS f16x8*)(lds + PG8_SB(b, h) + boff + n * 2048 + k * 1024); } while (0)
 #define PG8_MMA(ai, bj, At, Bt) do { __builtin_amdgcn_s_setprio(1); _Pragma("unroll") for (int m = 0; m < 4; ++m) _Pragma("unroll") for (int n = 0; n < 2; ++n) _Pragma("unroll") for (int k = 0; k < 2; ++k) \
@@ -112,7 +135,8 @@
                 for (int n = 0; n < 2; ++n) acc[a][b][m][n] = (f32x4){0.f, 0.f, 0.f, 0.f};
     f16x8 At[4][2], B0[2][2], B1[2][2];
     const char* cA = (const char*)g.A + (size_t)cur.pm * tstep; const char* cB = (const char*)g.Bt + (size_t)cur.pn * tstep;
-    PG8_STAGE(PG8_SB(0, 0), cB, voffB); PG8_STAGE(PG8_SB(0, 1), cB + bstep, voffB); PG8_STAGE(PG8_SA(0, 0), cA, voffA); PG8_STAGE(PG8_SA(0, 1), cA + hstep, voffA);
+    PG8_STAGE(PG8_SB(0, 0), cB, voffB); PG8_STAGE(PG8_SB(0, 1), cB + bstep, voffB); mid(); PG8_STAGE(PG8_SA(0, 0), cA, voffA); PG8_STAGE(PG8_SA(0, 1), cA + hstep, voffA);
+    pre();
     if (wr == 1) PG8_BAR;
     PG8_WAIT_V(2); PG8_BAR;
     PG8_STAGE(PG8_SB(1, 0), cB + kstep, voffB); PG8_STAGE(PG8_SA(1, 0), cA + kstep, voffA); PG8_STAGE(PG8_SB(1, 1), cB + bstep + kstep, voffB);
@@ -310,7 +334,7 @@
             u32x4 a[4], bb[4];
 #pragma unroll
             for (int m = 0; m < 4; ++m) { const size_t row = (size_t)u.pm * 256 + 128 * ai + 64 * wr + 16 * m + fr;
-                a[m] = *(const u32x4*)(ga + row * 1024 + col0); bb[m] = *(const u32x4*)(gb + row * 1024 + col0); }
+                a[m] = __builtin_nontemporal_load((const u32x4*)(ga + row * 1024 + col0)); bb[m] = *(const u32x4*)(gb + row * 1024 + col0); }
             asm volatile("" ::: "memory");
 #pragma unroll
             for (int m = 0; m < 4; ++m)
@@ -329,7 +353,7 @@
 #pragma unroll
         for (int ai = 0; ai < 2; ++ai)
 #pragma unroll
-            for (int m = 0; m < 4; ++m) { const size_t row = (size_t)u.pm * 256 + 128 * ai + 64 * wr + 16 * m + fr; bb[ai][m] = *(const u32x4*)(gb + row * 1024 + col0 + 16 * fq); }
+            for (int m = 0; m < 4; ++m) { const size_t row = (size_t)u.pm * 256 + 128 * ai + 64 * wr + 16 * m + fr; bb[ai][m] = __builtin_nontemporal_load((const u32x4*)(gb + row * 1024 + col0 + 16 * fq)); }
         asm volatile("" ::: "memory");
         const float sc = 1.0f / 255.0f;
 #pragma unroll
@@ -363,9 +387,9 @@
 #pragma unroll
             for (int ai = 0; ai < 2; ++ai)
 #pragma unroll
-                for (int m = 0; m < 4; ++m) { const size_t row = (size_t)u.pm * 256 + 128 * ai + 64 * wr + 16 * m + fr; rs[ai][m] = irs[row];
-#pragma unroll
-                    for (int bj = 0; bj < 2; ++bj) xh[ai][m][bj] = *(const u32x4*)(xn + row * 1024 + col0 + 32 * bj); }
+                for (int m = 0; m < 4; ++m) { const size_t row = (size_t)u.pm * 256 + 128 * ai + 64 * wr + 16 * m + fr; rs[ai][m] = __builtin_nontemporal_load(irs + row);
+#pragma unroll
+                    for (int bj = 0; bj < 2; ++bj) xh[ai][m][bj] = __builtin_nontemporal_load((const u32x4*)(xn + row * 1024 + col0 + 32 * bj)); }
             asm volatile("" ::: "memory");
 #pragma unroll
             for (int ai = 0; ai < 2; ++ai)
@@ -501,7 +525,9 @@
         else {
             f32x16 gt = f32x16{};
 #pragma unroll
-            for (int d0 = 0; d0 < 4; ++d0) { const float* kp = kmeanh + (r32 & 15) * HD + 16 * d0 + 8 * hi; const f32x4 ka = *(const f32x4*)kp, kb = *(const f32x4*)(kp + 4);
+            for (int d0 = 0; d0 < 4; ++d0) { f32x4 ka, kb;
+                if (rot0 < 0) { const float* kp = kmeanh + (r32 & 15) * HD + 16 * d0 + 8 * hi; ka = *(const f32x4*)kp; kb = *(const f32x4*)(kp + 4); }
+                else { const LAS float* kp = (const LAS float*)(shm + LDS_KM) + (r32 & 15) * HD + 16 * d0 + 8 * hi; ka = *(const LAS f32x4*)kp; kb = *(const LAS f32x4*)(kp + 4); }
                 f16x8 kh, kl;
 #pragma unroll
                 for (int e = 0; e < 4; ++e) { const float va = (r32 < 16) ? ka[e] : 0.f, vb = (r32 < 16) ? kb[e] : 0.f; kh[e] = (h16)va; kh[4 + e] = (h16)vb; kl[e] = (h16)(va - (float)kh[e]); kl[4 + e] = (h16)(vb - (float)kh[4 + e]); }
@@ -611,7 +637,7 @@
     CMASK(C0, C1, t); \
     resc = false; \
       \
-    if (!FIXED && (TYPE != 0 || __any(floor2 + wsf[64 + (LN) * 64 + 63] + cm > (float)THRL))) { float a = MX3(C0[0], C0[1], C1[0]), b_ = MX3(C0[2], C0[3], C1[1]); a = MX3(a, C1[2], C1[3]); \
+    if (!FIXED && (TYPE != 0 || (floor2 > (float)THRL && __any(floor2 + wsf[64 + (LN) * 64 + 63] + cm > (float)THRL)))) { float a = MX3(C0[0], C0[1], C1[0]), b_ = MX3(C0[2], C0[3], C1[1]); a = MX3(a, C1[2], C1[3]); \
       _Pragma("unroll") for (int r = 4; r < 16; r += 4) { a = MX3(a, C0[r], C0[r + 1]); b_ = MX3(b_, C0[r + 2], C0[r + 3]); a = MX3(a, C1[r], C1[r + 1]); b_ = MX3(b_, C1[r + 2], C1[r + 3]); } \
       float rm = __builtin_fmaxf(a, b_); { auto rr = __builtin_amdgcn_permlane32_swap(__float_as_uint(rm), __float_as_uint(rm), false, false); rm = __builtin_fmaxf(__uint_as_float(rr[0]), __uint_as_float(rr[1])); } \
       resc = false; \
@@ -763,6 +789,7 @@
     uni = (sum == G && G == 256u && full == 8u) ? 1u : 2u;
 }
 
+template <bool NL_INV = true>
 __device__ __forceinline__ void xcd_barrier(const XcdBarrier& b) {
     asm volatile("s_waitcnt vmcnt(0)" ::: "memory");
     __syncthreads();
@@ -781,16 +808,20 @@
             if (og + 1u == (tg + 1u) * nx) xb_add(&bar[XB_TOPGEN], 1u);
             else XB_SPIN(xb_ld(&bar[XB_TOPGEN]) == tg, bar);
             __builtin_amdgcn_fence(__ATOMIC_ACQUIRE, "agent");
+            if constexpr (!NL_INV) asm volatile("s_waitcnt vmcnt(0)" ::: "memory");
             xb_add(&bar[XB_XGEN(b.x)], 1u);
             asm volatile("s_waitcnt vmcnt(0)" ::: "memory");
         } else {
             XB_SPIN(xb_ld(&bar[XB_XGEN(b.x)]) == gen, bar);
-            __builtin_amdgcn_fence(__ATOMIC_ACQUIRE, "agent");
+            if constexpr (NL_INV) __builtin_amdgcn_fence(__ATOMIC_ACQUIRE, "agent"); else asm volatile("" ::: "memory");
             asm volatile("s_waitcnt vmcnt(0)" ::: "memory");
         }
     }
     __syncthreads();
 }
+
+struct SeamWait { unsigned* fl; unsigned* barw; bool on;
+    __device__ __forceinline__ void operator()() const { if (on) { if (threadIdx.x == 0) { XB_SPIN(xb_ld(fl) < 4u, barw); } asm volatile("" ::: "memory"); __builtin_amdgcn_s_barrier(); asm volatile("" ::: "memory"); } } };
 
 __device__ __forceinline__ float wave_sum(float v) {
 #pragma unroll
@@ -801,8 +832,10 @@
 __device__ __forceinline__ void p0_transpose_item(const float* W, int ldw, h16* WT, int ldt, int nblk, LAS float* scr, int item, int lane) {
     const int kb = item / nblk, nb = item % nblk, k0 = 64 * kb, n0 = 32 * nb;
     const float wsc = (ZSC && n0 < 4096 && (((n0 >> 9) & 3) == 3)) ? -LOG2E : 1.0f;
-#pragma unroll 8
-    for (int i = 0; i < 32; ++i) { const int kk = 2 * i + (lane >> 5); scr[kk * 33 + (lane & 31)] = W[(size_t)(k0 + kk) * ldw + n0 + (lane & 31)] * wsc; }
+#pragma unroll
+    for (int i = 0; i < 8; ++i) { const int kk = 8 * i + (lane >> 3), nn = 4 * (lane & 7);
+        const f32x4 w4 = __builtin_nontemporal_load((const f32x4*)(W + (size_t)(k0 + kk) * ldw + n0 + nn)) * wsc;
+        LAS float* d = scr + kk * 33 + nn; d[0] = w4[0]; d[1] = w4[1]; d[2] = w4[2]; d[3] = w4[3]; }
     asm volatile("s_waitcnt lgkmcnt(0)" ::: "memory");
     const int c = lane & 7;
 #pragma unroll
@@ -842,7 +875,7 @@
     h16* GA = (h16*)(ws + WS_GA); h16* GB = (h16*)(ws + WS_GB); float* irs = (float*)(ws + WS_IRS);
     const int lo = args.ph_lo, hi_ = args.ph_hi;
 #define IN(k) (lo <= (k) && (k) < hi_)
-#define GRID_BAR(k) do { if (IN(k) && IN((k) + 1)) xcd_barrier(bar); } while (0)
+#define GRID_BAR(k) do { if (IN(k) && IN((k) + 1)) xcd_barrier<((k) == 0)>(bar); } while (0)
 
     if (IN(0)) {
         LAS float* scr = (LAS float*)(lds + wave * 16384);
@@ -858,7 +891,11 @@
         }
         { const int gid = bx * 512 + tid;
           if (gid < BATCH * NH * 16 * HD) kmean[gid] = 0.f;
-          if (gid < 256) { const int wch = gid >> 6; const float* src = args.in[5 + wch]; gtab[gid] = src[gid & 63] * (((wch & 1) == 0) ? 8.0f * QSCALE : 8.0f); }
+          if (gid < 256) { const int wch = gid >> 6; const float* src = args.in[5 + wch]; const float gval = src[gid & 63]; gtab[gid] = gval * (((wch & 1) == 0) ? 8.0f * QSCALE : 8.0f);
+              float gm = fabsf(gval);
+#pragma unroll
+              for (int o = 1; o < 64; o <<= 1) gm = fmaxf(gm, __shfl_xor(gm, o));
+              if ((gid & 63) == 0) gtab[256 + wch] = gm; }
           if (gid < SEQ * 8) { const int pos = gid >> 3, i = gid & 7;
               const float invf = (i == 0) ? 1.0f : (i == 1) ? 0.1939227432012558f : (i == 2) ? 0.03760603070259094f : (i == 3) ? 0.007292664609849453f : (i == 4) ? 0.0014142135623842478f
                                : (i == 5) ? 0.00027424818836152554f : (i == 6) ? 5.3182957344688475e-05f : 1.0313385246263351e-05f;
@@ -877,32 +914,44 @@
         f32x4 v[4];
         if (gw < M) {
 #pragma unroll
-            for (int j = 0; j < 4; ++j) v[j] = ((const f32x4*)(x + (size_t)gw * DM) + lane)[64 * j]; }
+            for (int j = 0; j < 4; ++j) v[j] = __builtin_nontemporal_load((const f32x4*)(x + (size_t)gw * DM) + lane + 64 * j); }
         for (int m = gw; m < M; m += NGW) {
             f32x4 nv[4];
             const int mn = (m + NGW < M) ? m + NGW : m;
 #pragma unroll
-            for (int j = 0; j < 4; ++j) nv[j] = ((const f32x4*)(x + (size_t)mn * DM) + lane)[64 * j];
+            for (int j = 0; j < 4; ++j) nv[j] = __builtin_nontemporal_load((const f32x4*)(x + (size_t)mn * DM) + lane + 64 * j);
             float ss = 0.f; f32x4 d0 = {0.f, 0.f, 0.f, 0.f}, d1 = {0.f, 0.f, 0.f, 0.f};
 #pragma unroll
             for (int j = 0; j < 4; ++j) { ss += (v[j].x * v[j].x + v[j].y * v[j].y) + (v[j].z * v[j].z + v[j].w * v[j].w);
 #pragma unroll
                 for (int e = 0; e < 4; ++e) { d0 += gw0[j][e] * v[j][e]; d1 += gw1[j][e] * v[j][e]; } }
-            ss = wave_sum(ss);
+#define DPPF_(x, ctrl) __int_as_float(__builtin_amdgcn_update_dpp(0, __float_as_int(x), ctrl, 0xF, 0xF, true))
+#define SWAPSUM16_(a, b) ([&]{ auto r_ = __builtin_amdgcn_permlane16_swap(__float_as_uint(a), __float_as_uint(b), false, false); return __uint_as_float(r_[0]) + __uint_as_float(r_[1]); }())
+#define SWAPSUM32_(a, b) ([&]{ auto r_ = __builtin_amdgcn_permlane32_swap(__float_as_uint(a), __float_as_uint(b), false, false); return __uint_as_float(r_[0]) + __uint_as_float(r_[1]); }())
+            ss += DPPF_(ss, 0xB1); ss += DPPF_(ss, 0x4E); ss += DPPF_(ss, 0x141); ss += DPPF_(ss, 0x140); ss = SWAPSUM16_(ss, ss); ss = SWAPSUM32_(ss, ss);
             const float rvar = sqrtf(ss * (1.0f / DM) + RMS_EPS); const float rstd = 1.0f / rvar;
             if (lane == 0) irs[m] = rvar;
-            f32x4 a4; { const bool up = (lane & 32) != 0; const f32x4 keep = up ? d1 : d0, send = up ? d0 : d1;
-#pragma unroll
-                for (int e = 0; e < 4; ++e) a4[e] = keep[e] + __shfl_xor(send[e], 32); }
-            f32x2 a2; { const bool up = (lane & 16) != 0; const f32x2 keep = up ? (f32x2){a4[2], a4[3]} : (f32x2){a4[0], a4[1]}, send = up ? (f32x2){a4[0], a4[1]} : (f32x2){a4[2], a4[3]};
-                a2[0] = keep[0] + __shfl_xor(send[0], 16); a2[1] = keep[1] + __shfl_xor(send[1], 16); }
-            float a1; { const bool up = (lane & 8) != 0; const float keep = up ? a2[1] : a2[0], send = up ? a2[0] : a2[1]; a1 = keep + __shfl_xor(send, 8); }
-            a1 += __shfl_xor(a1, 4); a1 += __shfl_xor(a1, 2); a1 += __shfl_xor(a1, 1);
-            if ((lane & 7) == 0) { const float z = a1 * rstd + bfl; const float lf = fminf(z, 0.f) - log1pf(expf(-fabsf(z)));
+            f32x4 a4;
+#pragma unroll
+            for (int e = 0; e < 4; ++e) a4[e] = SWAPSUM32_(d0[e], d1[e]);
+            f32x2 a2; a2[0] = SWAPSUM16_(a4[0], a4[2]); a2[1] = SWAPSUM16_(a4[1], a4[3]);
+            float a1; { const bool up = (lane & 8) != 0; const float keep = up ? a2[1] : a2[0], send = up ? a2[0] : a2[1]; a1 = keep + DPPF_(send, 0x128); }
+            a1 += DPPF_(a1, 0xB1); a1 += DPPF_(a1, 0x4E); a1 += DPPF_(a1, 0x141);
+#undef DPPF_
+#undef SWAPSUM16_
+#undef SWAPSUM32_
+            if ((lane & 7) == 0) { const float z = a1 * rstd + bfl;
+                const float lf = fminf(z, 0.f) - 0.6931471805599453f * __builtin_amdgcn_logf(1.0f + __builtin_amdgcn_exp2f(-fabsf(z) * LOG2E));
                 const int bb = m >> 12, t = m & 4095; const int hd = ((lane >> 5) & 1) * 4 + ((lane >> 4) & 1) * 2 + ((lane >> 3) & 1); logf_[(size_t)(bb * NH + hd) * SEQ + t] = lf; }
-            u32x2* o8 = (u32x2*)(XN + (size_t)m * DM) + lane;
-#pragma unroll
-            for (int j = 0; j < 4; ++j) { const f32x4 hv = v[j] * rstd * gv[j]; u32x2 w; w.x = pg8::cvt_pk_f16(hv[0], hv[1]); w.y = pg8::cvt_pk_f16(hv[2], hv[3]); o8[64 * j] = w; }
+            u32x2 w[4];
+#pragma unroll
+            for (int j = 0; j < 4; ++j) { const f32x4 hv = v[j] * rstd * gv[j]; w[j].x = pg8::cvt_pk_f16(hv[0], hv[1]); w[j].y = pg8::cvt_pk_f16(hv[2], hv[3]); }
+            { const bool odd = (lane & 1) != 0; h16* xrow = XN + (size_t)m * DM + 8 * (lane >> 1);
+#pragma unroll
+              for (int jp = 0; jp < 2; ++jp) { const u32x2 mine = odd ? w[2 * jp + 1] : w[2 * jp], send = odd ? w[2 * jp] : w[2 * jp + 1];
+                  u32x2 recv; recv.x = (unsigned)__builtin_amdgcn_update_dpp(0, (int)send.x, 0xB1, 0xF, 0xF, true); recv.y = (unsigned)__builtin_amdgcn_update_dpp(0, (int)send.y, 0xB1, 0xF, 0xF, true);
+                  const u32x4 o = odd ? (u32x4){recv.x, recv.y, mine.x, mine.y} : (u32x4){mine.x, mine.y, recv.x, recv.y};
+                  *(u32x4*)(xrow + 256 * (2 * jp + (odd ? 1 : 0))) = o; } }
 #pragma unroll
             for (int j = 0; j < 4; ++j) v[j] = nv[j];
         }
@@ -913,60 +962,42 @@
     GRID_BAR(0);
 
     if (IN(1)) {
-        if (bx < BATCH * NH) {
-            const float* lf = logf_ + (size_t)bx * SEQ + tid * 8; const f32x4 a = *(const f32x4*)lf, b4 = *(const f32x4*)(lf + 4);
-            double pre[8]; double s = 0.0; const float vv[8] = {a[0], a[1], a[2], a[3], b4[0], b4[1], b4[2], b4[3]};
-#pragma unroll
-            for (int i = 0; i < 8; ++i) { s += (double)vv[i]; pre[i] = s; }
-            double incl = s;
-#pragma unroll
-            for (int o = 1; o < 64; o <<= 1) { const double t = __shfl_up(incl, o); if (lane >= o) incl += t; }
-            LAS double* wt = (LAS double*)lds;
-            if (lane == 63) wt[wave] = incl;
-            __syncthreads();
-            double off = incl - s;
-            for (int w = 0; w < wave; ++w) off += wt[w];
-            float* cp = cum + (size_t)bx * SEQ + tid * 8;
-            const double nl2e = -1.4426950408889634;
-            *(f32x4*)cp = (f32x4){(float)((off + pre[0]) * nl2e), (float)((off + pre[1]) * nl2e), (float)((off + pre[2]) * nl2e), (float)((off + pre[3]) * nl2e)};
-            *(f32x4*)(cp + 4) = (f32x4){(float)((off + pre[4]) * nl2e), (float)((off + pre[5]) * nl2e), (float)((off + pre[6]) * nl2e), (float)((off + pre[7]) * nl2e)};
-            __syncthreads();
-        }
         pg8::Gemm g{XN, Win_t, M, IN_WG, DM}; pg8::DealtOrder S; S.s.init(M, IN_WG, G, bx);
         pg8::EpiInProj E{bufs, GA, GB, gtab, b_gate, rope, kmean};
-        pg8::gemm_phase<pg8::EpiInProj, pg8::DealtOrder, true, true>(lds, g, S, E);
+        pg8::gemm_phase<pg8::EpiInProj, pg8::DealtOrder, true, true, 0, pg8::CumsumPre>(lds, g, S, E, pg8::CumsumPre{logf_, cum, bx, lds});
     }
 
     GRID_BAR(1);
 
     if (IN(2)) {
-        const int vcu2 = ((MISC[10] == 1u) && (MISC[12] != 0u) && G == 256) ? (int)bar.x * 32 + ((int)MISC[12] - 1) : vcu;
-        const int bh = vcu2 >> 3, s = vcu2 & 7, b = bh >> 3, h = bh & 7;
+        const int bh = vcu >> 3, s = vcu & 7, b = bh >> 3, h = bh & 7;
         if (G == 256) {
             const float* cb2h = cum + (size_t)bh * SEQ;
-            float gq = fabsf(gtab[lane]) * (0.125f / QSCALE), gk = fabsf(gtab[64 + lane]) * 0.125f, mq = fabsf(gtab[128 + lane]) * (0.125f / QSCALE), mk = fabsf(gtab[192 + lane]) * 0.125f;
-#pragma unroll
-            for (int o = 1; o < 64; o <<= 1) { gq = fmaxf(gq, __shfl_xor(gq, o)); gk = fmaxf(gk, __shfl_xor(gk, o)); mq = fmaxf(mq, __shfl_xor(mq, o)); mk = fmaxf(mk, __shfl_xor(mk, o)); }
+            const float gq = gtab[256], gk = gtab[257], mq = gtab[258], mk = gtab[259];
             const float lmax2f = 8.0f * gq * gk * LOG2E * 1.02f, lmax2m = 8.0f * mq * mk * LOG2E * 1.02f;
             const int qbA = s, qbB = 15 - s; int jsA, jsB;
-            { const float ceA = (lane < 4 * qbA + 4) ? cb2h[64 * lane + 63] : 0.f, ceB = (lane < 4 * qbB + 4) ? cb2h[64 * lane + 63] : 0.f, cuA = cb2h[256 * qbA], cuB = cb2h[256 * qbB];
-              const unsigned long long bA = __ballot((lane < 4 * qbA + 4) && ((ceA - cuA) + 2.0f * lmax2f >= -34.0f)), bB = __ballot((lane < 4 * qbB + 4) && ((ceB - cuB) + 2.0f * lmax2f >= -34.0f));
-              jsA = __builtin_amdgcn_readfirstlane(bA ? (int)__builtin_ctzll(bA) : 0) & ~1; if (jsA > 4 * qbA) jsA = 4 * qbA;
-              jsB = __builtin_amdgcn_readfirstlane(bB ? (int)__builtin_ctzll(bB) : 0) & ~1; if (jsB > 4 * qbB) jsB = 4 * qbB; }
             const size_t hoff = (size_t)bh * SEQ * HD;
             const h16 *FQ = bufs, *FK = bufs + BUF_ELEMS, *FV = bufs + 2 * BUF_ELEMS, *FZ = bufs + 3 * BUF_ELEMS, *MQ = bufs + 4 * BUF_ELEMS, *MK = bufs + 5 * BUF_ELEMS, *MV = bufs + 6 * BUF_ELEMS, *MZ = bufs + 7 * BUF_ELEMS;
             const float* kmh = kmean + (size_t)bh * 16 * HD;
+            if (wave < 4) fa::glds16(kmh + wave * 256 + lane * 4, (unsigned)__builtin_amdgcn_readfirstlane((unsigned)(size_t)lds + fa::LDS_KM + wave * 1024));
+            if (wave == 4) fa::glds4(cb2h + 64 * lane + 63, (unsigned)__builtin_amdgcn_readfirstlane((unsigned)(size_t)lds + fa::LDS_END));
+            if (wave == 5) fa::glds4(cb2h + 256 * ((lane & 1) ? qbB : qbA) + ((lane & 2) ? 255 : 0), (unsigned)__builtin_amdgcn_readfirstlane((unsigned)(size_t)lds + fa::LDS_END + 256));
             int rot = -1;
-            rot = fa::attn_unit<0, 8, false>(lds, b, h, qbA, FQ, FK, FV, FZ, Y, cb2h, -cb2h[256 * qbA + 255], jsA, nullptr, lmax2f, rot,
+            const bool mfix = lmax2m <= 14.0f;
+            if (mfix) rot = fa::attn_unit<1, 8, true>(lds, b, h, qbA, MQ, MK, MV, MZ, Y, nullptr, 0.f, 0, kmh, -lmax2m, rot, MK + hoff, MV + hoff, nullptr, 1);
+            else      rot = fa::attn_unit<1, 8, false>(lds, b, h, qbA, MQ, MK, MV, MZ, Y, nullptr, 0.f, 0, kmh, -lmax2m, rot, MK + hoff, MV + hoff, nullptr, 1);
+            const LAS float* cl = (const LAS float*)(lds + fa::LDS_END);
+            { const float ceA = cl[lane], ceB = ceA, cuA = cl[64], cuB = cl[65];
+              const unsigned long long bA = __ballot((lane < 4 * qbA + 4) && ((ceA - cuA) + 2.0f * lmax2f >= -32.0f)), bB = __ballot((lane < 4 * qbB + 4) && ((ceB - cuB) + 2.0f * lmax2f >= -32.0f));
+              jsA = __builtin_amdgcn_readfirstlane(bA ? (int)__builtin_ctzll(bA) : 0) & ~1; if (jsA > 4 * qbA) jsA = 4 * qbA;
+              jsB = __builtin_amdgcn_readfirstlane(bB ? (int)__builtin_ctzll(bB) : 0) & ~1; if (jsB > 4 * qbB) jsB = 4 * qbB; }
+            const float crefA = -cl[66], crefB = -cl[67];
+            const h16* nFK = FK + hoff + (size_t)jsA * 64 * HD; const h16* nFV = FV + hoff + (size_t)jsA * 64 * HD; const float* nFB = cb2h + jsA * 64 + 64;
+            if (mfix) rot = fa::attn_unit<1, 8, true>(lds, b, h, qbB, MQ, MK, MV, MZ, Y, nullptr, 0.f, 0, kmh, -lmax2m, rot, nFK, nFV, nFB, 0);
+            else      rot = fa::attn_unit<1, 8, false>(lds, b, h, qbB, MQ, MK, MV, MZ, Y, nullptr, 0.f, 0, kmh, -lmax2m, rot, nFK, nFV, nFB, 0);
+            rot = fa::attn_unit<0, 14, false>(lds, b, h, qbA, FQ, FK, FV, FZ, Y, cb2h, crefA, jsA, nullptr, lmax2f, rot,
                                              FK + hoff + (size_t)jsB * 64 * HD, FV + hoff + (size_t)jsB * 64 * HD, cb2h + jsB * 64 + 64, 0);
-            rot = fa::attn_unit<0, 8, false>(lds, b, h, qbB, FQ, FK, FV, FZ, Y, cb2h, -cb2h[256 * qbB + 255], jsB, nullptr, lmax2f, rot, MK + hoff, MV + hoff, nullptr, 1);
-            if (lmax2m <= 14.0f) {
-                rot = fa::attn_unit<1, 8, true>(lds, b, h, qbA, MQ, MK, MV, MZ, Y, nullptr, 0.f, 0, kmh, -lmax2m, rot, MK + hoff, MV + hoff, nullptr, 1);
-                (void)fa::attn_unit<1, 8, true>(lds, b, h, qbB, MQ, MK, MV, MZ, Y, nullptr, 0.f, 0, kmh, -lmax2m, rot, nullptr, nullptr, nullptr, -1);
-            } else {
-                rot = fa::attn_unit<1, 8, false>(lds, b, h, qbA, MQ, MK, MV, MZ, Y, nullptr, 0.f, 0, kmh, -lmax2m, rot, MK + hoff, MV + hoff, nullptr, 1);
-                (void)fa::attn_unit<1, 8, false>(lds, b, h, qbB, MQ, MK, MV, MZ, Y, nullptr, 0.f, 0, kmh, -lmax2m, rot, nullptr, nullptr, nullptr, -1);
-            }
+            (void)fa::attn_unit<0, 14, false>(lds, b, h, qbB, FQ, FK, FV, FZ, Y, cb2h, crefB, jsB, nullptr, lmax2f, rot, nullptr, nullptr, nullptr, -1);
         }
     }
 
@@ -983,12 +1014,19 @@
         pg8::gemm_phase<pg8::EpiMerge, pg8::OneTile, false>(lds, g, T34, E);
     }
 
-    GRID_BAR(3);
+    if (IN(3) && IN(4)) {
+        if (uni) {
+            asm volatile("s_waitcnt vmcnt(0)" ::: "memory");
+            __syncthreads();
+            if (threadIdx.x == 0) { unsigned* fl = bar.bar + 4096 + 32 * T34.pm;
+                xb_add(fl, 1u); }
+        } else xcd_barrier<false>(bar);
+    }
 
     if (IN(4)) {
         pg8::Gemm g{MERGED, Wout_t, M, DM, DM};
         pg8::EpiOut E{x, args.out, XN, irs, norm_g};
-        pg8::gemm_phase<pg8::EpiOut, pg8::OneTile, false>(lds, g, T34, E);
+        pg8::gemm_phase<pg8::EpiOut, pg8::OneTile, false, false, 16, pg8::NoPre, SeamWait>(lds, g, T34, E, pg8::NoPre(), SeamWait{bar.bar + 4096 + 32 * T34.pm, bar.bar, uni && IN(3) && IN(4)});
     }
 #undef IN
 #undef GRID_BAR
```

After: 414.6 us. -7.0%, faster.
